# Optimization experiments

Hardware: AMD Instinct MI355X
Metric: run time of the kernel (lower is better)

## Reference

```python
"""Four-layer hybrid decoder trunk (Griffin-style parallel gated merge).

Each layer:
  h = RMSNorm(x)
  z = h @ W_in  -> [q | k | v (3 dilation groups x 8 heads x 64) | ssm input (512) | gate_attn (D) | gate_ssm (D)]
  A = dilated causal sliding-window attention (LongNet mixture of dilations, QK-norm, NoPE),
      groups combined per head slot by their softmax denominators, projected 512 -> D
  S = S5 complex-diagonal SSM (32 groups of 16 channels, 64 complex states each, ZOH),
      Re(C x) + D u, GELU, GLU whose two projections map 512 -> D
  x = x + (sigmoid(gate_attn) * A + sigmoid(gate_ssm) * S) @ W_out
  x = x + SwiGLU(RMSNorm(x))
Input x: (BATCH, SEQ, D_MODEL) float32; output: (BATCH, SEQ, D_MODEL).
"""
import math
import jax, jax.numpy as jnp
from jax import lax


D_MODEL = 1024
BATCH = 2
SEQ = 8192
DEPTH = 4

HEAD_DIM = 64
HEADS_PER_GROUP = D_MODEL // 2 // HEAD_DIM
ATTN_PATTERN = ((128, 1), (512, 4), (2048, 16))
N_ATTN_GROUPS = len(ATTN_PATTERN)
ATTN_WIDTH = HEADS_PER_GROUP * HEAD_DIM
QKV_GROUP_WIDTH = N_ATTN_GROUPS * ATTN_WIDTH
BLK = 128
SSM_WIDTH = D_MODEL // 2
SSM_GROUP = 16
SSM_GROUPS = SSM_WIDTH // SSM_GROUP
SSM_STATE = 64
DT_MIN = 1e-3
DT_MAX = 1e-1
D_FF = ((8 * D_MODEL + 3 * 256 - 1) // (3 * 256)) * 256
EPS = 1e-6
IN_COLS = 3 * QKV_GROUP_WIDTH + SSM_WIDTH + 2 * D_MODEL
SPLIT_POINTS = (QKV_GROUP_WIDTH, 2 * QKV_GROUP_WIDTH, 3 * QKV_GROUP_WIDTH,
                3 * QKV_GROUP_WIDTH + SSM_WIDTH, 3 * QKV_GROUP_WIDTH + SSM_WIDTH + D_MODEL)


def rms_norm(t, gain):
    t32 = t.astype(jnp.float32)
    y = t32 * lax.rsqrt(jnp.mean(t32 * t32, axis=-1, keepdims=True) + EPS) * gain.astype(jnp.float32)
    return y.astype(t.dtype)


def head_rms_norm(t, gain):
    t32 = t.astype(jnp.float32)
    return t32 * lax.rsqrt(jnp.mean(t32 * t32, axis=-1, keepdims=True) + EPS) * gain.astype(jnp.float32)


def dilated_window_attention(q, k, v, window, dilation):
    """Causal attention of position t to t, t-d, t-2d, ..., t-(window//d)*d.
    q, k, v: (B, L, H, E) float32. Returns o (B, L, H, E) and log-denominator (B, L, H).
    Positions are split into d residue classes (strided gather); within each class the
    pattern is a causal band of span window//d, evaluated on 128-query blocks against
    the previous + current key block."""
    b_, L, H, E = q.shape
    span = window // dilation
    unit = dilation * BLK
    Lp = -(-L // unit) * unit
    M = Lp // dilation
    nb = M // BLK

    def to_blocks(t):
        t = jnp.pad(t, ((0, 0), (0, Lp - L), (0, 0), (0, 0)))
        t = t.reshape(b_, M, dilation, H, E).transpose(0, 2, 3, 1, 4)
        return t.reshape(b_, dilation, H, nb, BLK, E)

    def with_prev(t):
        prev = jnp.pad(t[:, :, :, :-1], ((0, 0), (0, 0), (0, 0), (1, 0), (0, 0), (0, 0)))
        return jnp.concatenate([prev, t], axis=4)

    qb = to_blocks(q)
    kw = with_prev(to_blocks(k))
    vw = with_prev(to_blocks(v))
    s = jnp.einsum('brhnqe,brhnke->brhnqk', qb, kw) * (HEAD_DIM ** -0.5)
    qi = jnp.arange(BLK)[:, None]
    ki = jnp.arange(2 * BLK)[None, :]
    dist = BLK + qi - ki
    blk = jnp.arange(nb)[:, None, None]
    mask = (dist >= 0) & (dist <= span) & (blk * BLK + ki - BLK >= 0)
    s = jnp.where(mask, s, -jnp.inf)
    m = jnp.max(s, axis=-1, keepdims=True)
    p = jnp.exp(s - m)
    denom = jnp.sum(p, axis=-1, keepdims=True)
    o = jnp.einsum('brhnqk,brhnke->brhnqe', p, vw) / denom
    lse = (m + jnp.log(denom))[..., 0]
    o = o.reshape(b_, dilation, H, M, E).transpose(0, 3, 1, 2, 4).reshape(b_, Lp, H, E)[:, :L]
    lse = lse.reshape(b_, dilation, H, M).transpose(0, 3, 1, 2).reshape(b_, Lp, H)[:, :L]
    return o, lse


def dilated_attention(q, k, v, g_q, g_k):
    b_, L, _ = q.shape
    shape = (b_, L, N_ATTN_GROUPS, HEADS_PER_GROUP, HEAD_DIM)
    q = head_rms_norm(q.reshape(shape), g_q)
    k = head_rms_norm(k.reshape(shape), g_k)
    v = v.reshape(shape).astype(jnp.float32)
    outs, lses = [], []
    for gi, (window, dilation) in enumerate(ATTN_PATTERN):
        o, lse = dilated_window_attention(q[:, :, gi], k[:, :, gi], v[:, :, gi], window, dilation)
        outs.append(o)
        lses.append(lse)
    w = jax.nn.softmax(jnp.stack(lses, axis=0), axis=0)
    out = jnp.sum(w[..., None] * jnp.stack(outs, axis=0), axis=0)
    return out.reshape(b_, L, ATTN_WIDTH)


def _complex_linear_combine(e1, e2):
    a1r, a1i, b1r, b1i = e1
    a2r, a2i, b2r, b2i = e2
    ar = a2r * a1r - a2i * a1i
    ai = a2r * a1i + a2i * a1r
    br = a2r * b1r - a2i * b1i + b2r
    bi = a2r * b1i + a2i * b1r + b2i
    return (ar, ai, br, bi)


def s5_ssm(u, lam_re, lam_im, log_dt, b_re, b_im, c_re, c_im, d_skip):
    """u: (B, L, SSM_WIDTH). Groups of 16 channels drive a 64-state complex diagonal
    system (MIMO within group). ZOH: Abar = exp(L dt), Bbar = (Abar - 1)/L * B.
    Returns Re(C x_t) + D u_t, shape (B, L, SSM_WIDTH), float32."""
    b_, L, _ = u.shape
    u = u.astype(jnp.float32)
    lr = lam_re.astype(jnp.float32)
    li = lam_im.astype(jnp.float32)
    dt = jnp.exp(log_dt.astype(jnp.float32))[:, None]
    mag = jnp.exp(lr * dt)
    ang = li * dt
    abar_re = mag * jnp.cos(ang)
    abar_im = mag * jnp.sin(ang)
    nr = abar_re - 1.0
    ni = abar_im
    den = lr * lr + li * li
    cr = ((nr * lr + ni * li) / den)[..., None]
    ci = ((ni * lr - nr * li) / den)[..., None]
    br = b_re.astype(jnp.float32)
    bi = b_im.astype(jnp.float32)
    bbar_re = cr * br - ci * bi
    bbar_im = cr * bi + ci * br
    ug = u.reshape(b_, L, SSM_GROUPS, SSM_GROUP)
    bu_re = jnp.einsum('blgc,gpc->lbgp', ug, bbar_re)
    bu_im = jnp.einsum('blgc,gpc->lbgp', ug, bbar_im)
    a_re = jnp.broadcast_to(abar_re[None, None], (L, 1, SSM_GROUPS, SSM_STATE))
    a_im = jnp.broadcast_to(abar_im[None, None], (L, 1, SSM_GROUPS, SSM_STATE))
    _, _, xr, xi = lax.associative_scan(_complex_linear_combine, (a_re, a_im, bu_re, bu_im), axis=0)
    y = (jnp.einsum('lbgp,gcp->blgc', xr, c_re.astype(jnp.float32))
         - jnp.einsum('lbgp,gcp->blgc', xi, c_im.astype(jnp.float32)))
    return y.reshape(b_, L, SSM_WIDTH) + d_skip.astype(jnp.float32) * u


def setup_inputs(seed: int = 0) -> dict:
    key = jax.random.key(seed)
    ks = jax.random.split(key, 24)
    f32 = jnp.float32

    def normal(k, shape, scale):
        return jax.random.normal(k, shape, f32) * scale

    n_idx = jnp.arange(SSM_STATE, dtype=f32)
    return {
        "x": normal(ks[0], (BATCH, SEQ, D_MODEL), 1.0),
        "g_mix": 1.0 + normal(ks[1], (DEPTH, D_MODEL), 0.02),
        "w_in": normal(ks[2], (DEPTH, D_MODEL, IN_COLS), D_MODEL ** -0.5),
        "g_q": 1.0 + normal(ks[3], (DEPTH, HEAD_DIM), 0.02),
        "g_k": 1.0 + normal(ks[4], (DEPTH, HEAD_DIM), 0.02),
        "w_attn_proj": normal(ks[5], (DEPTH, ATTN_WIDTH, D_MODEL), ATTN_WIDTH ** -0.5),
        "lambda_re": -0.5 + normal(ks[6], (DEPTH, SSM_GROUPS, SSM_STATE), 0.01),
        "lambda_im": math.pi * n_idx + normal(ks[7], (DEPTH, SSM_GROUPS, SSM_STATE), 0.01),
        "log_dt": jax.random.uniform(ks[8], (DEPTH, SSM_GROUPS), f32, math.log(DT_MIN), math.log(DT_MAX)),
        "b_re": normal(ks[9], (DEPTH, SSM_GROUPS, SSM_STATE, SSM_GROUP), (2 * SSM_GROUP) ** -0.5),
        "b_im": normal(ks[10], (DEPTH, SSM_GROUPS, SSM_STATE, SSM_GROUP), (2 * SSM_GROUP) ** -0.5),
        "c_re": normal(ks[11], (DEPTH, SSM_GROUPS, SSM_GROUP, SSM_STATE), (2 * SSM_STATE) ** -0.5),
        "c_im": normal(ks[12], (DEPTH, SSM_GROUPS, SSM_GROUP, SSM_STATE), (2 * SSM_STATE) ** -0.5),
        "d_skip": normal(ks[13], (DEPTH, SSM_WIDTH), 1.0),
        "w_glu_a": normal(ks[14], (DEPTH, SSM_WIDTH, D_MODEL), SSM_WIDTH ** -0.5),
        "w_glu_b": normal(ks[15], (DEPTH, SSM_WIDTH, D_MODEL), SSM_WIDTH ** -0.5),
        "w_out": normal(ks[16], (DEPTH, D_MODEL, D_MODEL), D_MODEL ** -0.5),
        "g_ffn": 1.0 + normal(ks[17], (DEPTH, D_MODEL), 0.02),
        "w_ffn_gate": normal(ks[18], (DEPTH, D_MODEL, D_FF), D_MODEL ** -0.5),
        "w_ffn_up": normal(ks[19], (DEPTH, D_MODEL, D_FF), D_MODEL ** -0.5),
        "w_ffn_down": normal(ks[20], (DEPTH, D_FF, D_MODEL), D_FF ** -0.5),
    }


def reference(x, g_mix, w_in, g_q, g_k, w_attn_proj, lambda_re, lambda_im, log_dt,
              b_re, b_im, c_re, c_im, d_skip, w_glu_a, w_glu_b, w_out,
              g_ffn, w_ffn_gate, w_ffn_up, w_ffn_down):
    for l in range(DEPTH):
        h = rms_norm(x, g_mix[l])
        z = h @ w_in[l]
        q, k, v, u, gate_a, gate_s = jnp.split(z, SPLIT_POINTS, axis=-1)
        a = dilated_attention(q, k, v, g_q[l], g_k[l]).astype(x.dtype)
        a_out = a @ w_attn_proj[l]
        y = s5_ssm(u, lambda_re[l], lambda_im[l], log_dt[l], b_re[l], b_im[l],
                   c_re[l], c_im[l], d_skip[l])
        y = jax.nn.gelu(y).astype(x.dtype)
        s_out = (y @ w_glu_a[l]) * jax.nn.sigmoid(y @ w_glu_b[l])
        mix = jax.nn.sigmoid(gate_a) * a_out + jax.nn.sigmoid(gate_s) * s_out
        x = x + mix @ w_out[l]
        h2 = rms_norm(x, g_ffn[l])
        x = x + (jax.nn.silu(h2 @ w_ffn_gate[l]) * (h2 @ w_ffn_up[l])) @ w_ffn_down[l]
    return x
```

## Files before the change

### kernel.hip

```cpp
#include <hip/hip_runtime.h>
#include <hip/hip_cooperative_groups.h>
#include <cstdio>
#include <cstdint>
namespace cg = cooperative_groups;

#ifndef REP_MASK
#define REP_MASK 0
#endif
#ifndef REP_PH
#define REP_PH 0
#endif
#ifndef REP_ATT
#define REP_ATT 0
#endif
#ifndef SYNC_X
#define SYNC_X 1
#endif
#define NREP(k) (((REP_MASK >> (k)) & 1) ? 2 : 1)
#ifndef MK_SINGLE
#define MK_SINGLE 1
#endif

namespace pg8 {
#define PG8_LAS __attribute__((address_space(3)))
typedef unsigned short bf16_t;
typedef short bf16x8 __attribute__((ext_vector_type(8)));
typedef float f32x4 __attribute__((ext_vector_type(4)));
typedef unsigned u32x4 __attribute__((ext_vector_type(4)));
constexpr int BM = 256, BK = 64, HALF = 128, HTB = HALF * BK * 2, STAGE_BYTES = 8 * HTB, NXCD = 8, WGM = 8;

__host__ __device__ __forceinline__ int lds_byte(int r, int c) { const int st = (r >> 4) * 2 + (c >> 5), rr = r & 15, cc = c & 31, ob = rr * 64 + cc * 2; return st * 1024 + (ob ^ (((ob >> 9) & 1) << 5)); }
__host__ __device__ __forceinline__ void stage_rc(int b, int& R, int& C) { const int st = b / 1024, sb = b % 1024, swz = sb ^ (((sb >> 9) & 1) << 5); R = (st >> 1) * 16 + swz / 64; C = (st & 1) * 32 + (swz % 64) / 2; }
__host__ __device__ __forceinline__ int perm32(int rho) { const int n = rho >> 4, i = rho & 15; return 8 * (i >> 2) + 4 * n + (i & 3); }

struct Unit { int pm, pn; };
struct Gemm { const bf16_t* A; const bf16_t* Bt; int M, N, K, lda; };

struct StaticOrder {
    int nM, nN, nwg, G, c;
    __host__ __device__ void init(int M, int N, int G_, int c_) { nM = M / BM; nN = N / BM; nwg = nM * nN; G = G_; c = c_; }
    __host__ __device__ bool next(int i, Unit& u) const {
        const long L = (long)i * G + c; if (L >= nwg) return false;
        int wgid = (int)L; { const int q = nwg / NXCD, r = nwg % NXCD, xcd = wgid % NXCD, off = wgid / NXCD; wgid = (xcd < r ? xcd * (q + 1) : r * (q + 1) + (xcd - r) * q) + off; }
        const int nig = WGM * nN, gid = wgid / nig, fm = gid * WGM, gsz = (nM - fm) < WGM ? (nM - fm) : WGM;
        u.pm = fm + ((wgid % nig) % gsz); u.pn = (wgid % nig) / gsz; return true;
    }
    __device__ __forceinline__ void a_ready(const Unit&) const {}
    __device__ __forceinline__ void done(const Unit&) const {}
};
struct PairOrder {
    StaticOrder base;
    __host__ __device__ bool next(int i, Unit& u) const { Unit b; if (!base.next(i >> 1, b)) return false; u.pm = b.pm; u.pn = 2 * b.pn + (i & 1); return true; }
    __device__ __forceinline__ void a_ready(const Unit&) const {}
    __device__ __forceinline__ void done(const Unit&) const {}
};

__device__ __forceinline__ unsigned cvt_pk_bf16(float lo, float hi) { unsigned r; asm volatile("v_cvt_pk_bf16_f32 %0, %1, %2" : "=v"(r) : "v"(lo), "v"(hi)); return r; }
__device__ __forceinline__ float bf_lo(unsigned w) { return __uint_as_float(w << 16); }
__device__ __forceinline__ float bf_hi(unsigned w) { return __uint_as_float(w & 0xffff0000u); }
__device__ __forceinline__ float sigmoidf_(float x) { return __builtin_amdgcn_rcpf(1.0f + __builtin_amdgcn_exp2f(-1.44269504089f * x)); }

__device__ __forceinline__ float row_rstd(const float* SSP, size_t row) {
    const f32x4* p = (const f32x4*)(SSP + row * 16); const f32x4 a = p[0], b = p[1], c = p[2], d = p[3];
    const float ss = ((a[0] + a[1]) + (a[2] + a[3])) + ((b[0] + b[1]) + (b[2] + b[3])) + ((c[0] + c[1]) + (c[2] + c[3])) + ((d[0] + d[1]) + (d[2] + d[3]));
    return rsqrtf(ss * (1.0f / 1024.0f) + 1e-6f);
}
struct EpiZ {
    static constexpr bool PERM = true, AFTER_DRAIN = false;
    bf16_t* QH; bf16_t* UG; const float* SS; const PG8_LAS float* rst; int pbase;
    __device__ __forceinline__ void operator()(const f32x4 (&acc)[2][2][4][2], const Unit& u, int wr, int wc, int fr, int fq) const {
        const int row0 = u.pm * BM + wr * 64 + fr;
        float rs[2][4];
#pragma unroll
        for (int ai = 0; ai < 2; ++ai)
#pragma unroll
            for (int m = 0; m < 4; ++m) { const int rr = row0 + ai * HALF + m * 16, rl = rr - pbase; rs[ai][m] = ((unsigned)rl < 2048u) ? rst[rl] : row_rstd(SS, (size_t)rr); }
        if (u.pn < 18) {
            const int which = u.pn / 6, colt = (u.pn % 6) * 256;
#pragma unroll
            for (int bj = 0; bj < 2; ++bj) { const int col = colt + bj * HALF + wc * 32 + 8 * fq, gi = col >> 9, h = (col >> 6) & 7, e = col & 63, dsh = 2 * gi;
#pragma unroll
                for (int ai = 0; ai < 2; ++ai)
#pragma unroll
                    for (int m = 0; m < 4; ++m) { const int row = row0 + ai * HALF + m * 16, b = row >> 13, t = row & 8191, idx = ((t & ((1 << dsh) - 1)) << (13 - dsh)) + (t >> dsh);
                        const f32x4 v0 = acc[ai][bj][m][0] * rs[ai][m], v1 = acc[ai][bj][m][1] * rs[ai][m];
                        u32x4 w; w.x = cvt_pk_bf16(v0[0], v0[1]); w.y = cvt_pk_bf16(v0[2], v0[3]); w.z = cvt_pk_bf16(v1[0], v1[1]); w.w = cvt_pk_bf16(v1[2], v1[3]);
                        *(u32x4*)(QH + ((((size_t)(which * 2 + b) * 3 + gi) * 8 + h) * 8192 + idx) * 64 + e) = w; } }
        } else {
            const int col0 = (u.pn - 18) * BM + wc * 32 + 8 * fq; const bool sg = u.pn >= 20;
#pragma unroll
            for (int ai = 0; ai < 2; ++ai)
#pragma unroll
                for (int m = 0; m < 4; ++m) { bf16_t* rowp = UG + (size_t)(row0 + ai * HALF + m * 16) * 2560 + col0;
#pragma unroll
                    for (int bj = 0; bj < 2; ++bj) { f32x4 v0 = acc[ai][bj][m][0] * rs[ai][m], v1 = acc[ai][bj][m][1] * rs[ai][m];
                        if (sg) {
#pragma unroll
                            for (int j = 0; j < 4; ++j) { v0[j] = sigmoidf_(v0[j]); v1[j] = sigmoidf_(v1[j]); } }
                        u32x4 w; w.x = cvt_pk_bf16(v0[0], v0[1]); w.y = cvt_pk_bf16(v0[2], v0[3]); w.z = cvt_pk_bf16(v1[0], v1[1]); w.w = cvt_pk_bf16(v1[2], v1[3]);
                        *(u32x4*)(rowp + bj * HALF) = w; } }
        }
    }
};
struct EpiGate1 {
    static constexpr bool PERM = true, AFTER_DRAIN = false;
    bf16_t* O; int ldc; const bf16_t* G; int ldg;
    __device__ __forceinline__ void operator()(const f32x4 (&acc)[2][2][4][2], const Unit& u, int wr, int wc, int fr, int fq) const {
        const int row0 = u.pm * BM + wr * 64 + fr, col0 = u.pn * BM + wc * 32 + 8 * fq;
#pragma unroll
        for (int ai = 0; ai < 2; ++ai)
#pragma unroll
            for (int m = 0; m < 4; ++m) { const size_t r = (size_t)(row0 + ai * HALF + m * 16);
#pragma unroll
                for (int bj = 0; bj < 2; ++bj) { const f32x4 v0 = acc[ai][bj][m][0], v1 = acc[ai][bj][m][1];
                    const u32x4 g = *(const u32x4*)(G + r * ldg + col0 + bj * HALF);
                    u32x4 w; w.x = cvt_pk_bf16(v0[0] * bf_lo(g.x), v0[1] * bf_hi(g.x)); w.y = cvt_pk_bf16(v0[2] * bf_lo(g.y), v0[3] * bf_hi(g.y));
                    w.z = cvt_pk_bf16(v1[0] * bf_lo(g.z), v1[1] * bf_hi(g.z)); w.w = cvt_pk_bf16(v1[2] * bf_lo(g.w), v1[3] * bf_hi(g.w));
                    *(u32x4*)(O + r * ldc + col0 + bj * HALF) = w; }
                asm volatile("" ::: "memory"); }
    }
};
struct EpiGlu {
    static constexpr bool PERM = true, AFTER_DRAIN = false;
    bf16_t* O; int ldc; const bf16_t* G; int ldg;
    __device__ __forceinline__ void operator()(const f32x4 (&acc)[2][2][4][2], const Unit& u, int wr, int wc, int fr, int fq) const {
        const int row0 = u.pm * BM + wr * 64 + fr, col0 = u.pn * HALF + wc * 32 + 8 * fq;
#pragma unroll
        for (int ai = 0; ai < 2; ++ai)
#pragma unroll
            for (int m = 0; m < 4; ++m) { const size_t r = (size_t)(row0 + ai * HALF + m * 16);
                const u32x4 g = *(const u32x4*)(G + r * ldg + col0); const u32x4 t = *(const u32x4*)(O + r * ldc + col0);
                const f32x4 a0 = acc[ai][0][m][0], a1 = acc[ai][0][m][1], b0 = acc[ai][1][m][0], b1 = acc[ai][1][m][1];
                u32x4 w;
                w.x = cvt_pk_bf16(bf_lo(t.x) + bf_lo(g.x) * a0[0] * sigmoidf_(b0[0]), bf_hi(t.x) + bf_hi(g.x) * a0[1] * sigmoidf_(b0[1]));
                w.y = cvt_pk_bf16(bf_lo(t.y) + bf_lo(g.y) * a0[2] * sigmoidf_(b0[2]), bf_hi(t.y) + bf_hi(g.y) * a0[3] * sigmoidf_(b0[3]));
                w.z = cvt_pk_bf16(bf_lo(t.z) + bf_lo(g.z) * a1[0] * sigmoidf_(b1[0]), bf_hi(t.z) + bf_hi(g.z) * a1[1] * sigmoidf_(b1[1]));
                w.w = cvt_pk_bf16(bf_lo(t.w) + bf_lo(g.w) * a1[2] * sigmoidf_(b1[2]), bf_hi(t.w) + bf_hi(g.w) * a1[3] * sigmoidf_(b1[3]));
                *(u32x4*)(O + r * ldc + col0) = w; asm volatile("" ::: "memory"); }
    }
};
struct EpiSwiglu {
    static constexpr bool PERM = true, AFTER_DRAIN = false;
    bf16_t* O; int ldc; const float* SS; const PG8_LAS float* rst; int pbase;
    __device__ __forceinline__ void operator()(const f32x4 (&acc)[2][2][4][2], const Unit& u, int wr, int wc, int fr, int fq) const {
        const int row0 = u.pm * BM + wr * 64 + fr, col0 = u.pn * HALF + wc * 32 + 8 * fq;
#pragma unroll
        for (int ai = 0; ai < 2; ++ai)
#pragma unroll
            for (int m = 0; m < 4; ++m) { const size_t r = (size_t)(row0 + ai * HALF + m * 16);
                const int rl = (int)r - pbase; const float rs = ((unsigned)rl < 2048u) ? rst[rl] : row_rstd(SS, r);
                const f32x4 a0 = acc[ai][0][m][0] * rs, a1 = acc[ai][0][m][1] * rs, b0 = acc[ai][1][m][0] * rs, b1 = acc[ai][1][m][1] * rs;
                u32x4 w;
                w.x = cvt_pk_bf16(a0[0] * sigmoidf_(a0[0]) * b0[0], a0[1] * sigmoidf_(a0[1]) * b0[1]);
                w.y = cvt_pk_bf16(a0[2] * sigmoidf_(a0[2]) * b0[2], a0[3] * sigmoidf_(a0[3]) * b0[3]);
                w.z = cvt_pk_bf16(a1[0] * sigmoidf_(a1[0]) * b1[0], a1[1] * sigmoidf_(a1[1]) * b1[1]);
                w.w = cvt_pk_bf16(a1[2] * sigmoidf_(a1[2]) * b1[2], a1[3] * sigmoidf_(a1[3]) * b1[3]);
                *(u32x4*)(O + r * ldc + col0) = w; }
    }
};
struct EpiResid {
    static constexpr bool PERM = false, AFTER_DRAIN = false;
    const float* R; float* C; int ldc; bf16_t* XB; float* SS;
    __device__ __forceinline__ void operator()(const f32x4 (&acc)[2][2][4][2], const Unit& u, int wr, int wc, int fr, int fq) const {
        const int row0 = u.pm * BM + wr * 64 + fr, col0 = u.pn * BM + wc * 32 + 4 * fq;
#pragma unroll
        for (int ai = 0; ai < 2; ++ai)
#pragma unroll
            for (int m = 0; m < 4; ++m) { const int row = row0 + ai * HALF + m * 16; const size_t off = (size_t)row * ldc + col0; float ss = 0.f;
#pragma unroll
                for (int bj = 0; bj < 2; ++bj)
#pragma unroll
                    for (int n = 0; n < 2; ++n) { const f32x4 rv = *(const f32x4*)(R + off + bj * HALF + n * 16); const f32x4 o = acc[ai][bj][m][n] + rv; *(f32x4*)(C + off + bj * HALF + n * 16) = o;
                        ss += (o[0] * o[0] + o[1] * o[1]) + (o[2] * o[2] + o[3] * o[3]);
                        unsigned w0 = cvt_pk_bf16(o[0], o[1]), w1 = cvt_pk_bf16(o[2], o[3]); typedef unsigned u32x2_ __attribute__((ext_vector_type(2))); *(u32x2_*)(XB + off + bj * HALF + n * 16) = (u32x2_){w0, w1}; }
                ss += __shfl_xor(ss, 16); ss += __shfl_xor(ss, 32);
                if (fq == 0) SS[(size_t)row * 16 + u.pn * 4 + wc] = ss;
                asm volatile("" ::: "memory"); }
    }
};

template <class Epi, class Sched, bool ALIGN_EPI = false, bool SP2 = false>
__device__ __forceinline__ void gemm_phase(PG8_LAS unsigned char* lds, const int tid, const Gemm g, const Sched& S, const Epi& E) {
    const int wid = __builtin_amdgcn_readfirstlane(tid >> 6), lane = tid & 63, wr = wid >> 2, wc = wid & 3, fr = lane & 15, fq = lane >> 4;
    const int K = g.K, nt = K / BK, lda = g.lda;
    unsigned voffA[2], voffB[2];
#pragma unroll
    for (int i = 0; i < 2; ++i) { int R, C; stage_rc(tid * 16 + i * 8192, R, C); const int Rb = Epi::PERM ? ((R & ~31) + perm32(R & 31)) : R;
        voffA[i] = (unsigned)(R * lda + C) * 2u; voffB[i] = (unsigned)(Rb * K + C) * 2u; }
    const size_t kstep = (size_t)(BK * 2);
    const size_t hA = (size_t)HALF * lda * 2, hB = (size_t)HALF * K * 2;
    const size_t tA = 2 * hA, tB = 2 * hB;
    const unsigned ldsw = (unsigned)wid * 1024u;
    const int aoff = lds_byte(wr * 64 + fr, fq * 8), boff = lds_byte(wc * 32 + fr, fq * 8);
#define PG8_SA(b, h) (((b) * 2 + (h)) * HTB)
#define PG8_SB(b, h) ((4 + (b) * 2 + (h)) * HTB)
#define PG8_STAGE(bufoff, gbase, voff) do { _Pragma("unroll") for (int _i = 0; _i < 2; ++_i) \
        __builtin_amdgcn_global_load_lds((const unsigned*)((const char*)(gbase) + (voff)[_i]), (PG8_LAS unsigned*)(lds + (bufoff) + ldsw + _i * 8192), 16, 0, 0); } while (0)
#define PG8_LDA(dst, b, h) do { _Pragma("unroll") for (int m = 0; m < 4; ++m) _Pragma("unroll") for (int k = 0; k < 2; ++k) dst[m][k] = *(const PG8_LAS bf16x8*)(lds + PG8_SA(b, h) + aoff + m * 2048 + k * 1024); } while (0)
#define PG8_LDB(dst, b, h) do { _Pragma("unroll") for (int n = 0; n < 2; ++n) _Pragma("unroll") for (int k = 0; k < 2; ++k) dst[n][k] = *(const PG8_LAS bf16x8*)(lds + PG8_SB(b, h) + boff + n * 2048 + k * 1024); } while (0)
#define PG8_MMA(ai, bj, At, Bt) do { __builtin_amdgcn_s_setprio(1); _Pragma("unroll") for (int m = 0; m < 4; ++m) _Pragma("unroll") for (int n = 0; n < 2; ++n) _Pragma("unroll") for (int k = 0; k < 2; ++k) \
        acc[ai][bj][m][n] = __builtin_amdgcn_mfma_f32_16x16x32_bf16(Bt[n][k], At[m][k], acc[ai][bj][m][n], 0, 0, 0); __builtin_amdgcn_s_setprio(0); } while (0)
#define PG8_WAIT_V(n) asm volatile("s_waitcnt vmcnt(" #n ")" ::: "memory")
#define PG8_WAIT_L(n) asm volatile("s_waitcnt lgkmcnt(" #n ")" ::: "memory")
#define PG8_BAR __builtin_amdgcn_s_barrier()
#define PG8_SCHED __builtin_amdgcn_sched_barrier(0)
    Unit cur, nxt; int ui = 0;
    if (!S.next(0, cur)) return;
    f32x4 acc[2][2][4][2];
#pragma unroll
    for (int a = 0; a < 2; ++a)
#pragma unroll
        for (int b = 0; b < 2; ++b)
#pragma unroll
            for (int m = 0; m < 4; ++m)
#pragma unroll
                for (int n = 0; n < 2; ++n) acc[a][b][m][n] = (f32x4){0.f, 0.f, 0.f, 0.f};
    bf16x8 At[4][2], B0[2][2], B1[2][2];
    const char* cA = (const char*)g.A + (size_t)cur.pm * tA; const char* cB = (const char*)g.Bt + (size_t)cur.pn * tB;
    S.a_ready(cur);
    if constexpr (SP2) {
        PG8_STAGE(PG8_SB(0, 0), cB, voffB); PG8_STAGE(PG8_SB(0, 1), cB + hB, voffB); PG8_STAGE(PG8_SA(0, 0), cA, voffA); PG8_STAGE(PG8_SA(0, 1), cA + hA, voffA);
        if (wr == 1) PG8_BAR;
        PG8_WAIT_V(2); PG8_BAR;
        PG8_STAGE(PG8_SB(1, 0), cB + kstep, voffB); PG8_STAGE(PG8_SA(1, 0), cA + kstep, voffA); PG8_STAGE(PG8_SB(1, 1), cB + hB + kstep, voffB);
        PG8_WAIT_V(6); PG8_BAR;
    } else {
        PG8_STAGE(PG8_SB(0, 0), cB, voffB); PG8_STAGE(PG8_SA(0, 0), cA, voffA); PG8_STAGE(PG8_SB(0, 1), cB + hB, voffB); PG8_STAGE(PG8_SA(0, 1), cA + hA, voffA);
        if (wr == 1) PG8_BAR;
        PG8_WAIT_V(4); PG8_BAR;
        PG8_STAGE(PG8_SB(1, 0), cB + kstep, voffB); PG8_STAGE(PG8_SA(1, 0), cA + kstep, voffA); PG8_STAGE(PG8_SB(1, 1), cB + hB + kstep, voffB);
        PG8_WAIT_V(6); PG8_BAR;
    }
    for (;;) {
        const bool has_next = S.next(ui + 1, nxt);
        const char* nA = has_next ? (const char*)g.A + (size_t)nxt.pm * tA : cA; const char* nB = has_next ? (const char*)g.Bt + (size_t)nxt.pn * tB : cB;
        for (int t = 0; t < nt; t += 2) {
            const bool last = (t == nt - 2);
            const char* a1 = cA + (size_t)(t + 1) * kstep;
            const char* a2 = last ? nA : cA + (size_t)(t + 2) * kstep; const char* b2 = last ? nB : cB + (size_t)(t + 2) * kstep;
            const char* a3 = a2 + kstep; const char* b3 = b2 + kstep;
            if (last && has_next) S.a_ready(nxt);
            if constexpr (SP2) {
            PG8_LDB(B0, 0, 0); PG8_LDB(B1, 0, 1); PG8_SCHED; PG8_LDA(At, 0, 0); PG8_STAGE(PG8_SA(1, 1), a1 + hA, voffA);
            PG8_WAIT_V(8); PG8_WAIT_L(0); PG8_BAR; PG8_MMA(0, 0, At, B0); PG8_MMA(0, 1, At, B1); PG8_BAR; PG8_SCHED;
            PG8_LDA(At, 0, 1); PG8_STAGE(PG8_SB(0, 0), b2, voffB); PG8_STAGE(PG8_SB(0, 1), b2 + hB, voffB); PG8_STAGE(PG8_SA(0, 0), a2, voffA);
            PG8_WAIT_V(8); PG8_WAIT_L(0); PG8_BAR; PG8_MMA(1, 0, At, B0); PG8_MMA(1, 1, At, B1); PG8_BAR; PG8_SCHED;
            PG8_LDB(B0, 1, 0); PG8_LDB(B1, 1, 1); PG8_SCHED; PG8_LDA(At, 1, 0); PG8_STAGE(PG8_SA(0, 1), a2 + hA, voffA);
            PG8_WAIT_V(8); PG8_WAIT_L(0); PG8_BAR; PG8_MMA(0, 0, At, B0); PG8_MMA(0, 1, At, B1); PG8_BAR; PG8_SCHED;
            PG8_LDA(At, 1, 1); PG8_STAGE(PG8_SB(1, 0), b3, voffB); PG8_STAGE(PG8_SB(1, 1), b3 + hB, voffB); PG8_STAGE(PG8_SA(1, 0), a3, voffA);
            PG8_WAIT_V(8); PG8_WAIT_L(0); PG8_BAR; PG8_MMA(1, 0, At, B0); PG8_MMA(1, 1, At, B1); PG8_BAR; PG8_SCHED;
            } else {
            PG8_LDB(B0, 0, 0); PG8_SCHED; PG8_LDA(At, 0, 0); PG8_STAGE(PG8_SA(1, 1), a1 + hA, voffA);
            PG8_WAIT_L(8); PG8_BAR; PG8_WAIT_L(0); PG8_MMA(0, 0, At, B0); PG8_BAR; PG8_SCHED;
            PG8_LDB(B1, 0, 1); PG8_STAGE(PG8_SB(0, 0), b2, voffB);
            PG8_BAR; PG8_WAIT_L(0); PG8_MMA(0, 1, At, B1); PG8_BAR;
            PG8_LDA(At, 0, 1); PG8_STAGE(PG8_SA(0, 0), a2, voffA);
            PG8_BAR; PG8_WAIT_L(0); PG8_MMA(1, 0, At, B0); PG8_BAR; PG8_SCHED;
            PG8_STAGE(PG8_SB(0, 1), b2 + hB, voffB);
            PG8_WAIT_V(6); PG8_BAR; PG8_MMA(1, 1, At, B1); PG8_BAR;
            PG8_LDB(B0, 1, 0); PG8_SCHED; PG8_LDA(At, 1, 0); PG8_STAGE(PG8_SA(0, 1), a2 + hA, voffA);
            PG8_WAIT_L(8); PG8_BAR; PG8_WAIT_L(0); PG8_MMA(0, 0, At, B0); PG8_BAR; PG8_SCHED;
            PG8_LDB(B1, 1, 1); PG8_STAGE(PG8_SB(1, 0), b3, voffB);
            PG8_BAR; PG8_WAIT_L(0); PG8_MMA(0, 1, At, B1); PG8_BAR;
            PG8_LDA(At, 1, 1); PG8_STAGE(PG8_SA(1, 0), a3, voffA);
            PG8_BAR; PG8_WAIT_L(0); PG8_MMA(1, 0, At, B0); PG8_BAR; PG8_SCHED;
            PG8_STAGE(PG8_SB(1, 1), b3 + hB, voffB);
            PG8_WAIT_V(6); PG8_BAR; PG8_MMA(1, 1, At, B1); PG8_BAR;
            }
        }
        if constexpr (ALIGN_EPI) { if (wr == 0) PG8_BAR; }
        if constexpr (!Epi::AFTER_DRAIN) { E(acc, cur, wr, wc, fr, fq); S.done(cur); }
        if (!has_next) break;
#pragma unroll
        for (int a = 0; a < 2; ++a)
#pragma unroll
            for (int b = 0; b < 2; ++b)
#pragma unroll
                for (int m = 0; m < 4; ++m)
#pragma unroll
                    for (int n = 0; n < 2; ++n) acc[a][b][m][n] = (f32x4){0.f, 0.f, 0.f, 0.f};
        cur = nxt; cA = nA; cB = nB; ++ui;
        if constexpr (ALIGN_EPI) { if (wr == 1) PG8_BAR; }
    }
    PG8_WAIT_V(0);
    if constexpr (!ALIGN_EPI) { if (wr == 0) PG8_BAR; }
    PG8_BAR;
#undef PG8_SA
#undef PG8_SB
#undef PG8_STAGE
#undef PG8_LDA
#undef PG8_LDB
#undef PG8_MMA
#undef PG8_WAIT_V
#undef PG8_WAIT_L
#undef PG8_BAR
#undef PG8_SCHED
}
}

typedef unsigned short bf16;
typedef short bf16x8 __attribute__((ext_vector_type(8)));
typedef float f32x4 __attribute__((ext_vector_type(4)));
typedef unsigned u32x4 __attribute__((ext_vector_type(4)));
typedef unsigned u32x2 __attribute__((ext_vector_type(2)));
#define LAS __attribute__((address_space(3)))

constexpr int NWAVES = 8, NTHR = 512;
constexpr int DM = 1024, SEQ = 8192, MTOK = 16384, DEPTH = 4;
constexpr int INC = 7168, DFF = 2816, AW = 512;
constexpr int COL_Q = 0, COL_K = 1536, COL_V = 3072, COL_U = 4608, COL_GA = 5120, COL_GS = 6144;
constexpr int UGP = 2560;
constexpr int TC = 32, NCH = MTOK / TC  , CHB = SEQ / TC  ;
constexpr float EPS = 1e-6f;

constexpr size_t OFF_IN = 0, OFF_P = 7340032, OFF_GLU = 7864320, OFF_OUT = 8912896, OFF_GU = 9961472, OFF_DN = 15728640, LAYER_W = 18612224;
constexpr size_t MiB = 1u << 20;
constexpr size_t WS_SS1 = 65536, WS_SS2 = 131072;
constexpr size_t WS_WB = 1 * MiB, WS_Z = 143 * MiB, WS_ACT = 367 * MiB, WS_Y = 399 * MiB, WS_LSE = 415 * MiB, WS_TAB = 417 * MiB, TAB_STRIDE = 9 * MiB,
                 WS_S = 435 * MiB, WS_XP = 443 * MiB, WS_END = 447 * MiB;
constexpr size_t TB_KT = 0, TB_AT = 768 * 1024, TB_E = 1 * MiB, TB_P = 5 * MiB;
static_assert(WS_WB + 4 * LAYER_W * 2 <= WS_Z && WS_Z + (size_t)MTOK * INC * 2 <= WS_ACT, "ws map");
constexpr int LDS_BYTES = 147456;

struct Args { const float* in[21]; float* out; unsigned char* ws; int ph_lo, ph_hi; };

__device__ __forceinline__ unsigned f2bf(float f) { unsigned u = __float_as_uint(f); return (u + 0x7fffu + ((u >> 16) & 1u)) >> 16; }
__device__ __forceinline__ unsigned pk2(float lo, float hi) { unsigned r; asm("v_cvt_pk_bf16_f32 %0, %1, %2" : "=v"(r) : "v"(lo), "v"(hi)); return r; }
__device__ __forceinline__ float bflo(unsigned w) { return __uint_as_float(w << 16); }
__device__ __forceinline__ float bfhi(unsigned w) { return __uint_as_float(w & 0xffff0000u); }
__device__ __forceinline__ float wave_sum(float v) {
#pragma unroll
    for (int o = 1; o < 64; o <<= 1) v += __shfl_xor(v, o);
    return v;
}

__device__ __forceinline__ void transpose_item(const float* W, int K, int N, bf16* WT, int il_off, float* scr, int item, int lane, const float* gk = nullptr) {
    const int nblk = N / 32, kb = item / nblk, nb = item % nblk, k0 = 64 * kb, n0 = 32 * nb;
#pragma unroll 8
    for (int i = 0; i < 32; ++i) { const int kk = 2 * i + (lane >> 5); float v = W[(size_t)(k0 + kk) * N + n0 + (lane & 31)]; if (gk) v *= gk[k0 + kk]; scr[kk * 33 + (lane & 31)] = v; }
    __builtin_amdgcn_s_waitcnt(0xc07f); asm volatile("" ::: "memory");
    const int drow = (il_off < 0) ? n0 : (n0 / 128) * 256 + il_off + (n0 % 128);
    const int c = lane & 7;
#pragma unroll
    for (int j = 0; j < 4; ++j) { const int n = (lane >> 3) + 8 * j; const float* s = scr + (8 * c) * 33 + n;
        u32x4 o; o.x = pk2(s[0 * 33], s[1 * 33]); o.y = pk2(s[2 * 33], s[3 * 33]); o.z = pk2(s[4 * 33], s[5 * 33]); o.w = pk2(s[6 * 33], s[7 * 33]);
        *(u32x4*)(WT + (size_t)(drow + n) * K + k0 + 8 * c) = o; }
    __builtin_amdgcn_s_waitcnt(0xc07f); asm volatile("" ::: "memory");
}
__device__ __forceinline__ void phase_weights(const Args& a, int zero, bf16* WB, float* ldsf, int gw, int ngw, int wave, int lane) {
    float* scr = ldsf + wave * 4096;
    constexpr int PER_LAYER = 9088;
    for (int it = gw; it < DEPTH * PER_LAYER; it += ngw) {
        const int l = it / PER_LAYER; int r = it % PER_LAYER; bf16* wl = WB + (size_t)l * LAYER_W;
        if (r < 3584) { transpose_item(a.in[2 + zero] + (size_t)l * DM * INC, DM, INC, wl + OFF_IN, -1, scr, r, lane, a.in[1 + zero] + l * DM); continue; } r -= 3584;
        if (r < 256) { transpose_item(a.in[5 + zero] + (size_t)l * AW * DM, AW, DM, wl + OFF_P, -1, scr, r, lane); continue; } r -= 256;
        if (r < 256) { transpose_item(a.in[14 + zero] + (size_t)l * AW * DM, AW, DM, wl + OFF_GLU, 0, scr, r, lane); continue; } r -= 256;
        if (r < 256) { transpose_item(a.in[15 + zero] + (size_t)l * AW * DM, AW, DM, wl + OFF_GLU, 128, scr, r, lane); continue; } r -= 256;
        if (r < 512) { transpose_item(a.in[16 + zero] + (size_t)l * DM * DM, DM, DM, wl + OFF_OUT, -1, scr, r, lane); continue; } r -= 512;
        if (r < 1408) { transpose_item(a.in[18 + zero] + (size_t)l * DM * DFF, DM, DFF, wl + OFF_GU, 0, scr, r, lane, a.in[17 + zero] + l * DM); continue; } r -= 1408;
        if (r < 1408) { transpose_item(a.in[19 + zero] + (size_t)l * DM * DFF, DM, DFF, wl + OFF_GU, 128, scr, r, lane, a.in[17 + zero] + l * DM); continue; } r -= 1408;
        transpose_item(a.in[20 + zero] + (size_t)l * DFF * DM, DFF, DM, wl + OFF_DN, -1, scr, r, lane);
    }
}

__device__ __forceinline__ void phase_xprep(const float* x, bf16* out, float* SS, int gw, int ngw, int lane) {
    for (int m = gw; m < MTOK; m += ngw) {
        const f32x4* xr = (const f32x4*)(x + (size_t)m * DM) + lane;
        f32x4 v[4]; float s = 0.f;
#pragma unroll
        for (int j = 0; j < 4; ++j) { v[j] = xr[64 * j]; s += (v[j].x * v[j].x + v[j].y * v[j].y) + (v[j].z * v[j].z + v[j].w * v[j].w); }
        s = wave_sum(s);
        u32x2* o8 = (u32x2*)(out + (size_t)m * DM) + lane;
#pragma unroll
        for (int j = 0; j < 4; ++j) { u32x2 w; w.x = pk2(v[j].x, v[j].y); w.y = pk2(v[j].z, v[j].w); o8[64 * j] = w; }
        if (lane < 16) SS[(size_t)m * 16 + lane] = (lane == 0) ? s : 0.f;
    }
}

__device__ __forceinline__ void ssm_pre_item(const Args& a, int zero, int l, int g, unsigned char* tab, float* L, int tid) {
    float* pw = L; float* bb = L + 4224; float* cc = L + 6272;
    const float* lam_re = a.in[6 + zero] + (size_t)(l * 32 + g) * 64; const float* lam_im = a.in[7 + zero] + (size_t)(l * 32 + g) * 64;
    const float* b_re = a.in[9 + zero] + (size_t)(l * 32 + g) * 1024; const float* b_im = a.in[10 + zero] + (size_t)(l * 32 + g) * 1024;
    const float* c_re = a.in[11 + zero] + (size_t)(l * 32 + g) * 1024; const float* c_im = a.in[12 + zero] + (size_t)(l * 32 + g) * 1024;
    const float ldt = a.in[8 + zero][l * 32 + g];
    const double INV_2PI = 0.15915494309189533577, TWO_PI = 6.283185307179586476925;
    float brv[2], biv[2], crv[2], civ[2], lrv[5], liv[5];
#pragma unroll
    for (int q = 0; q < 2; ++q) { const int i = tid + NTHR * q; brv[q] = b_re[i]; biv[q] = b_im[i]; crv[q] = c_re[i]; civ[q] = c_im[i]; }
#pragma unroll
    for (int q = 0; q < 5; ++q) { const int i = tid + NTHR * q, p = i & 63; lrv[q] = lam_re[p]; liv[q] = lam_im[p]; }
    const float dt = expf(ldt);
#pragma unroll
    for (int q = 0; q < 2; ++q) { const int i = tid + NTHR * q, p = i >> 4; const float lr = lam_re[p], li = lam_im[p];
        const double angle = (double)li * (double)dt; const double rr = angle - TWO_PI * rint(angle * INV_2PI);
        float sn, cs; sincosf((float)rr, &sn, &cs); const float mag = expf(lr * dt);
        const float nr = mag * cs - 1.0f, ni = mag * sn, den = lr * lr + li * li;
        const float cr = (nr * lr + ni * li) / den, ci = (ni * lr - nr * li) / den;
        bb[i * 2] = cr * brv[q] - ci * biv[q]; bb[i * 2 + 1] = cr * biv[q] + ci * brv[q];
        cc[i * 2] = crv[q]; cc[i * 2 + 1] = civ[q]; }
#pragma unroll
    for (int q = 0; q < 5; ++q) { const int i = tid + NTHR * q; if (i < 33 * 64) { const int j = i >> 6;
        const double angle = (double)liv[q] * (double)dt * (double)j; const double rr = angle - TWO_PI * rint(angle * INV_2PI);
        float sn, cs; sincosf((float)rr, &sn, &cs); const float mag = expf(lrv[q] * dt * (float)j);
        pw[i * 2] = mag * cs; pw[i * 2 + 1] = mag * sn; } }
    __syncthreads();
    bf16* KT = (bf16*)(tab + TB_KT) + (size_t)g * 32 * 256; bf16* E = (bf16*)(tab + TB_E) + (size_t)g * 128 * 512; bf16* P = (bf16*)(tab + TB_P) + (size_t)g * 512 * 128;
    float* AT = (float*)(tab + TB_AT) + g * 128;
    { const int j = tid >> 4, c = tid & 15; float acc16[16];
#pragma unroll
      for (int q = 0; q < 16; ++q) acc16[q] = 0.f;
      for (int p = 0; p < 64; ++p) { const float Cr = cc[(c * 64 + p) * 2], Ci = cc[(c * 64 + p) * 2 + 1], wr_ = pw[(j * 64 + p) * 2], wi_ = pw[(j * 64 + p) * 2 + 1];
          const float tr = Cr * wr_ - Ci * wi_, ti = Cr * wi_ + Ci * wr_; const f32x4* b4 = (const f32x4*)(bb + p * 32);
#pragma unroll
          for (int q = 0; q < 8; ++q) { const f32x4 bv = b4[q]; acc16[2 * q] += tr * bv.x - ti * bv.y; acc16[2 * q + 1] += tr * bv.z - ti * bv.w; } }
      u32x4 o0, o1; o0.x = pk2(acc16[0], acc16[1]); o0.y = pk2(acc16[2], acc16[3]); o0.z = pk2(acc16[4], acc16[5]); o0.w = pk2(acc16[6], acc16[7]);
      o1.x = pk2(acc16[8], acc16[9]); o1.y = pk2(acc16[10], acc16[11]); o1.z = pk2(acc16[12], acc16[13]); o1.w = pk2(acc16[14], acc16[15]);
      *(u32x4*)(KT + (size_t)tid * 16) = o0; *(u32x4*)(KT + (size_t)tid * 16 + 8) = o1; }
    for (int i8 = tid; i8 < 128 * 64; i8 += NTHR) { const int row = i8 >> 6, k8 = i8 & 63, p = row & 63, s_ = k8 >> 1, c0 = (k8 & 1) * 8, j = 31 - s_;
        const float wr_ = pw[(j * 64 + p) * 2], wi_ = pw[(j * 64 + p) * 2 + 1]; const f32x4* b4 = (const f32x4*)(bb + (p * 16 + c0) * 2); float v[8];
#pragma unroll
        for (int q = 0; q < 4; ++q) { const f32x4 bv = b4[q];
            v[2 * q] = (row < 64) ? (wr_ * bv.x - wi_ * bv.y) : (wr_ * bv.y + wi_ * bv.x); v[2 * q + 1] = (row < 64) ? (wr_ * bv.z - wi_ * bv.w) : (wr_ * bv.w + wi_ * bv.z); }
        u32x4 o; o.x = pk2(v[0], v[1]); o.y = pk2(v[2], v[3]); o.z = pk2(v[4], v[5]); o.w = pk2(v[6], v[7]);
        *(u32x4*)(E + (size_t)i8 * 8) = o; }
    for (int i8 = tid; i8 < 512 * 16; i8 += NTHR) { const int row = i8 >> 4, q0 = (i8 & 15) * 8, p0 = q0 & 63, t = row >> 4, c = row & 15, j = t + 1;
        const f32x4* c4 = (const f32x4*)(cc + (c * 64 + p0) * 2); const f32x4* w4 = (const f32x4*)(pw + (j * 64 + p0) * 2); float v[8];
#pragma unroll
        for (int q = 0; q < 4; ++q) { const f32x4 cv = c4[q], wv = w4[q];
            v[2 * q] = (q0 < 64) ? (cv.x * wv.x - cv.y * wv.y) : -(cv.x * wv.y + cv.y * wv.x); v[2 * q + 1] = (q0 < 64) ? (cv.z * wv.z - cv.w * wv.w) : -(cv.z * wv.w + cv.w * wv.z); }
        u32x4 o; o.x = pk2(v[0], v[1]); o.y = pk2(v[2], v[3]); o.z = pk2(v[4], v[5]); o.w = pk2(v[6], v[7]);
        *(u32x4*)(P + (size_t)i8 * 8) = o; }
    if (tid < 64) { AT[tid] = pw[(32 * 64 + tid) * 2]; AT[64 + tid] = pw[(32 * 64 + tid) * 2 + 1]; }
    __syncthreads();
}

constexpr int QP = 72, VP = 272;
constexpr int LQ_OFF = 0, LK_OFF = 128 * QP * 2, LV_OFF = LK_OFF + 256 * QP * 2;
constexpr size_t QPLANE = (size_t)2 * 3 * 8 * 8192 * 64;
struct AttnItem { int gi, h, b, n; size_t qrow0; };
__device__ __forceinline__ AttnItem attn_decode(int item) {
    AttnItem A; int it = item; const int rn = it & 63; it >>= 6; A.h = it & 7; it >>= 3; A.gi = it % 3; A.b = it / 3;
    const int dsh = 2 * A.gi, nbsh = 6 - dsh; const int r = rn >> nbsh; A.n = rn & ((1 << nbsh) - 1);
    A.qrow0 = ((size_t)(A.b * 3 + A.gi) * 8 + A.h) * 8192 + (size_t)r * (8192 >> dsh) + 128 * A.n;
    return A;
}
__device__ __forceinline__ void attn_load(const AttnItem& A, const bf16* QH, int tid, u32x4 (&qv)[2], u32x4 (&kv)[4], u32x4 (&vv)[4]) {
    const bf16* qp = QH + A.qrow0 * 64 + tid * 8;
#pragma unroll
    for (int rd = 0; rd < 2; ++rd) qv[rd] = *(const u32x4*)(qp + rd * 4096);
#pragma unroll
    for (int rd = 0; rd < 4; ++rd) {
        if (A.n > 0 || rd >= 2) { const bf16* p = qp + QPLANE + (rd - 2) * 4096; kv[rd] = *(const u32x4*)p; vv[rd] = *(const u32x4*)(p + QPLANE); }
        else { kv[rd] = (u32x4){0u, 0u, 0u, 0u}; vv[rd] = (u32x4){0u, 0u, 0u, 0u}; } }
}
__device__ __forceinline__ void attn_stage(const float* gq, const float* gk, unsigned char* lds, int tid, const u32x4 (&qv)[2], const u32x4 (&kv)[4], const u32x4 (&vv)[4]) {
    asm volatile("" : "+v"(tid));
    bf16* Qs = (bf16*)(lds + LQ_OFF); bf16* Ks = (bf16*)(lds + LK_OFF); bf16* Vt = (bf16*)(lds + LV_OFF);
    const int chunk = tid & 7, rowi = tid >> 3;
    float gqv[8], gkv[8];
#pragma unroll
    for (int i = 0; i < 8; ++i) { gqv[i] = gq[chunk * 8 + i] * 0.125f; gkv[i] = gk[chunk * 8 + i]; }
#pragma unroll
    for (int rd = 0; rd < 2; ++rd) { float f[8]; f[0] = bflo(qv[rd].x); f[1] = bfhi(qv[rd].x); f[2] = bflo(qv[rd].y); f[3] = bfhi(qv[rd].y); f[4] = bflo(qv[rd].z); f[5] = bfhi(qv[rd].z); f[6] = bflo(qv[rd].w); f[7] = bfhi(qv[rd].w);
        float ss = 0.f;
#pragma unroll
        for (int i = 0; i < 8; ++i) ss += f[i] * f[i];
        ss += __shfl_xor(ss, 1); ss += __shfl_xor(ss, 2); ss += __shfl_xor(ss, 4);
        const float rs = 1.0f / sqrtf(ss * (1.f / 64.f) + EPS);
        u32x4 w; w.x = pk2(f[0] * rs * gqv[0], f[1] * rs * gqv[1]); w.y = pk2(f[2] * rs * gqv[2], f[3] * rs * gqv[3]); w.z = pk2(f[4] * rs * gqv[4], f[5] * rs * gqv[5]); w.w = pk2(f[6] * rs * gqv[6], f[7] * rs * gqv[7]);
        *(u32x4*)(Qs + (rowi + 64 * rd) * QP + chunk * 8) = w; }
#pragma unroll
    for (int rd = 0; rd < 4; ++rd) { float f[8]; f[0] = bflo(kv[rd].x); f[1] = bfhi(kv[rd].x); f[2] = bflo(kv[rd].y); f[3] = bfhi(kv[rd].y); f[4] = bflo(kv[rd].z); f[5] = bfhi(kv[rd].z); f[6] = bflo(kv[rd].w); f[7] = bfhi(kv[rd].w);
        float ss = 0.f;
#pragma unroll
        for (int i = 0; i < 8; ++i) ss += f[i] * f[i];
        ss += __shfl_xor(ss, 1); ss += __shfl_xor(ss, 2); ss += __shfl_xor(ss, 4);
        const float rs = 1.0f / sqrtf(ss * (1.f / 64.f) + EPS);
        u32x4 w; w.x = pk2(f[0] * rs * gkv[0], f[1] * rs * gkv[1]); w.y = pk2(f[2] * rs * gkv[2], f[3] * rs * gkv[3]); w.z = pk2(f[4] * rs * gkv[4], f[5] * rs * gkv[5]); w.w = pk2(f[6] * rs * gkv[6], f[7] * rs * gkv[7]);
        const int ki = rowi + 64 * rd;
        *(u32x4*)(Ks + ki * QP + chunk * 8) = w;
        bf16* vp = Vt + (chunk * 8) * VP + (ki ^ (chunk << 2));
        vp[0 * VP] = (bf16)(vv[rd].x & 0xffffu); vp[1 * VP] = (bf16)(vv[rd].x >> 16); vp[2 * VP] = (bf16)(vv[rd].y & 0xffffu); vp[3 * VP] = (bf16)(vv[rd].y >> 16);
        vp[4 * VP] = (bf16)(vv[rd].z & 0xffffu); vp[5 * VP] = (bf16)(vv[rd].z >> 16); vp[6 * VP] = (bf16)(vv[rd].w & 0xffffu); vp[7 * VP] = (bf16)(vv[rd].w >> 16); }
}
__device__ __forceinline__ void attn_compute(const AttnItem& A, bf16* QH, float* LSE, unsigned char* lds, int tid) {
    asm volatile("" : "+v"(tid));
    const bf16* Qs = (const bf16*)(lds + LQ_OFF); const bf16* Ks = (const bf16*)(lds + LK_OFF); const bf16* Vt = (const bf16*)(lds + LV_OFF);
    const int n = A.n;
    const int w = tid >> 6, lane = tid & 63, fr = lane & 15, fq = lane >> 4, kt0 = w & ~1;
    bf16x8 qf[2];
#pragma unroll
    for (int kk = 0; kk < 2; ++kk) qf[kk] = *(const bf16x8*)(Qs + (16 * w + fr) * QP + 32 * kk + 8 * fq);
    f32x4 s[10];
#pragma unroll
    for (int t = 0; t < 10; ++t) { s[t] = (f32x4){0.f, 0.f, 0.f, 0.f};
#pragma unroll
        for (int kk = 0; kk < 2; ++kk) { const bf16x8 kf = *(const bf16x8*)(Ks + (16 * (kt0 + t) + fr) * QP + 32 * kk + 8 * fq); s[t] = __builtin_amdgcn_mfma_f32_16x16x32_bf16(kf, qf[kk], s[t], 0, 0, 0); }
        if (t & 1) __builtin_amdgcn_sched_barrier(0); }
    const int qi = 16 * w + fr; float mx = -INFINITY;
    const int dbase = 16 * (kt0 - w) + 4 * fq - fr, kbase = 16 * kt0 + 4 * fq - ((n > 0) ? 0 : 128);
#pragma unroll
    for (int t = 0; t < 10; ++t)
#pragma unroll
        for (int j = 0; j < 4; ++j) { const int dlt = dbase + 16 * t + j; const int bad = (dlt | (128 - dlt) | (kbase + 16 * t + j)) >> 31;
            s[t][j] += __int_as_float(bad & (int)0xff800000); mx = fmaxf(mx, s[t][j]); }
    mx = fmaxf(mx, __shfl_xor(mx, 16)); mx = fmaxf(mx, __shfl_xor(mx, 32));
    float sum = 0.f;
#pragma unroll
    for (int t = 0; t < 10; ++t)
#pragma unroll
        for (int j = 0; j < 4; ++j) { const float p = __builtin_amdgcn_exp2f((s[t][j] - mx) * 1.44269504089f); s[t][j] = p; sum += p; }
    sum += __shfl_xor(sum, 16); sum += __shfl_xor(sum, 32);
    f32x4 o[4];
#pragma unroll
    for (int dt = 0; dt < 4; ++dt) o[dt] = (f32x4){0.f, 0.f, 0.f, 0.f};
#pragma unroll
    for (int jj = 0; jj < 5; ++jj) {
        u32x4 pw; pw.x = pk2(s[2 * jj][0], s[2 * jj][1]); pw.y = pk2(s[2 * jj][2], s[2 * jj][3]); pw.z = pk2(s[2 * jj + 1][0], s[2 * jj + 1][1]); pw.w = pk2(s[2 * jj + 1][2], s[2 * jj + 1][3]);
        const bf16x8 pf = __builtin_bit_cast(bf16x8, pw);
#pragma unroll
        for (int dt = 0; dt < 4; ++dt) { const int dd = 16 * dt + fr, sw = ((dd >> 3) & 7) << 2, kb = 32 * (kt0 / 2 + jj) + 4 * fq;
            const bf16* vr = Vt + dd * VP;
            const u32x2 lo = *(const u32x2*)(vr + (kb ^ sw)), hi = *(const u32x2*)(vr + ((kb + 16) ^ sw)); u32x4 vw; vw.x = lo.x; vw.y = lo.y; vw.z = hi.x; vw.w = hi.y;
            o[dt] = __builtin_amdgcn_mfma_f32_16x16x32_bf16(__builtin_bit_cast(bf16x8, vw), pf, o[dt], 0, 0, 0); }
        __builtin_amdgcn_sched_barrier(0); }
    const float inv = 1.0f / sum;
    const size_t prow = A.qrow0 + qi;
    bf16* op = QH + prow * 64 + 4 * fq;
#pragma unroll
    for (int dt = 0; dt < 4; ++dt) { u32x2 w2; w2.x = pk2(o[dt][0] * inv, o[dt][1] * inv); w2.y = pk2(o[dt][2] * inv, o[dt][3] * inv); *(u32x2*)(op + 16 * dt) = w2; }
    if (fq == 0) LSE[prow] = mx + logf(sum);
}

__device__ __forceinline__ void ssm_s1_item(int item, const bf16* Z, unsigned char* ws, const unsigned char* tab, int tid) {
    const int g = item >> 3, mt = item & 7, w = tid >> 6, lane = tid & 63, fr = lane & 15, fq = lane >> 4, sub = w & 3, nh = w >> 2;
    const int chunk = 64 * mt + 16 * sub + fr;
    const bf16* E = (const bf16*)(tab + TB_E) + (size_t)g * 128 * 512; float* S = (float*)(ws + WS_S);
    const bf16* up = Z + ((size_t)chunk * TC + (fq >> 1)) * UGP + 16 * g + 8 * (fq & 1);
    const bf16* ep = E + (size_t)(64 * nh + fr) * 512 + 8 * fq;
    f32x4 acc[4];
#pragma unroll
    for (int nt = 0; nt < 4; ++nt) acc[nt] = (f32x4){0.f, 0.f, 0.f, 0.f};
#pragma unroll 4
    for (int ks = 0; ks < 16; ++ks) {
        const bf16x8 uf = *(const bf16x8*)(up + (size_t)(2 * ks) * UGP);
#pragma unroll
        for (int nt = 0; nt < 4; ++nt) { const bf16x8 ef = *(const bf16x8*)(ep + (size_t)(16 * nt) * 512 + 32 * ks); acc[nt] = __builtin_amdgcn_mfma_f32_16x16x32_bf16(ef, uf, acc[nt], 0, 0, 0); }
    }
#pragma unroll
    for (int nt = 0; nt < 4; ++nt) *(f32x4*)(S + ((size_t)chunk * 32 + g) * 128 + 64 * nh + 16 * nt + 4 * fq) = acc[nt];
}

__device__ __forceinline__ void ssm_carry_item(int item, unsigned char* ws, const unsigned char* tab, float* L, int tid) {
    const int b = item >> 5, g = item & 31;
    const float* S = (const float*)(ws + WS_S); bf16* XP = (bf16*)(ws + WS_XP); const float* AT = (const float*)(tab + TB_AT) + g * 128;
#pragma unroll 4
    for (int i = 0; i < 16; ++i) { const int idx = i * NTHR + tid, k = idx >> 5, q4 = idx & 31;
        *(f32x4*)(L + k * 128 + 4 * q4) = *(const f32x4*)(S + ((size_t)(b * CHB + k) * 32 + g) * 128 + 4 * q4); }
    __syncthreads();
    if (tid < 64) {
        const int p = tid; const float ar = AT[p], ai = AT[64 + p]; float xr = 0.f, xi = 0.f;
        bf16* xo = XP + ((size_t)(b * CHB) * 32 + g) * 128 + p;
#pragma unroll 8
        for (int k = 0; k < CHB; ++k) {
            xo[(size_t)k * 32 * 128] = (bf16)f2bf(xr); xo[(size_t)k * 32 * 128 + 64] = (bf16)f2bf(xi);
            const float sr = L[k * 128 + p], si = L[k * 128 + 64 + p];
            const float nr = ar * xr - ai * xi + sr, ni = ar * xi + ai * xr + si; xr = nr; xi = ni;
        }
    }
    __syncthreads();
}

__device__ __forceinline__ void phase_merge(const bf16* QH, bf16* Aout, const float* LSE, int vt, int nvt) {
    for (int i = vt; i < MTOK * 64; i += nvt) { const int row = i >> 6, h = (i >> 3) & 7, ch = i & 7, b = row >> 13, t = row & 8191;
        const size_t r0 = ((size_t)(b * 3 + 0) * 8 + h) * 8192 + t;
        const size_t r1 = ((size_t)(b * 3 + 1) * 8 + h) * 8192 + ((t & 3) << 11) + (t >> 2);
        const size_t r2 = ((size_t)(b * 3 + 2) * 8 + h) * 8192 + ((t & 15) << 9) + (t >> 4);
        const float l0 = LSE[r0], l1 = LSE[r1], l2 = LSE[r2];
        const float mx = fmaxf(l0, fmaxf(l1, l2)); float w0 = expf(l0 - mx), w1 = expf(l1 - mx), w2 = expf(l2 - mx); const float inv = 1.0f / (w0 + w1 + w2); w0 *= inv; w1 *= inv; w2 *= inv;
        const u32x4 a0 = *(const u32x4*)(QH + r0 * 64 + ch * 8), a1 = *(const u32x4*)(QH + r1 * 64 + ch * 8), a2 = *(const u32x4*)(QH + r2 * 64 + ch * 8);
        u32x4 o;
        o.x = pk2(w0 * bflo(a0.x) + w1 * bflo(a1.x) + w2 * bflo(a2.x), w0 * bfhi(a0.x) + w1 * bfhi(a1.x) + w2 * bfhi(a2.x));
        o.y = pk2(w0 * bflo(a0.y) + w1 * bflo(a1.y) + w2 * bflo(a2.y), w0 * bfhi(a0.y) + w1 * bfhi(a1.y) + w2 * bfhi(a2.y));
        o.z = pk2(w0 * bflo(a0.z) + w1 * bflo(a1.z) + w2 * bflo(a2.z), w0 * bfhi(a0.z) + w1 * bfhi(a1.z) + w2 * bfhi(a2.z));
        o.w = pk2(w0 * bflo(a0.w) + w1 * bflo(a1.w) + w2 * bflo(a2.w), w0 * bfhi(a0.w) + w1 * bfhi(a1.w) + w2 * bfhi(a2.w));
        *(u32x4*)(Aout + (size_t)row * AW + h * 64 + ch * 8) = o; }
}

__device__ __forceinline__ float gelu_tanh(float y) { const float z = 1.5957691216f * (y + 0.044715f * y * y * y); return y * __builtin_amdgcn_rcpf(1.0f + __builtin_amdgcn_exp2f(-1.44269504089f * z)); }
__device__ __forceinline__ void ssm_s3_item(int item, const float* dskip, const bf16* Z, bf16* Y, unsigned char* ws, const unsigned char* tab, int tid) {
    const int g = item >> 3, mt = item & 7, w = tid >> 6, lane = tid & 63, fr = lane & 15, fq = lane >> 4;
    const bf16* KT = (const bf16*)(tab + TB_KT) + (size_t)g * 32 * 256; const bf16* P = (const bf16*)(tab + TB_P) + (size_t)g * 512 * 128; const bf16* XP = (const bf16*)(ws + WS_XP);
    const float* dsk = dskip + g * 16 + 4 * fq;
    const float d0 = dsk[0], d1 = dsk[1], d2 = dsk[2], d3 = dsk[3];
    const int chunk0 = 64 * mt + fr;
    const int shalf = fq >> 1, c20 = 8 * (fq & 1);
#pragma unroll 1
    for (int ti = 0; ti < 4; ++ti) {
        const int t = (ti == 0) ? w : (ti == 1) ? 15 - w : (ti == 2) ? 16 + w : 31 - w;
        f32x4 acc[4];
#pragma unroll
        for (int mi = 0; mi < 4; ++mi) acc[mi] = (f32x4){0.f, 0.f, 0.f, 0.f};
        const int nks = (t >> 1) + 1;
#pragma unroll 2
        for (int ks = 0; ks < nks; ++ks) {
            const int s = 2 * ks + shalf, lag = t - s;
            bf16x8 wf = (bf16x8){0, 0, 0, 0, 0, 0, 0, 0};
            if (lag >= 0) wf = *(const bf16x8*)(KT + (size_t)lag * 256 + fr * 16 + c20);
#pragma unroll
            for (int mi = 0; mi < 4; ++mi) { const bf16x8 uf = *(const bf16x8*)(Z + ((size_t)(chunk0 + 16 * mi) * TC + s) * UGP + 16 * g + c20);
                acc[mi] = __builtin_amdgcn_mfma_f32_16x16x32_bf16(wf, uf, acc[mi], 0, 0, 0); }
        }
#pragma unroll
        for (int k2 = 0; k2 < 4; ++k2) {
            const bf16x8 wf = *(const bf16x8*)(P + (size_t)(t * 16 + fr) * 128 + 32 * k2 + 8 * fq);
#pragma unroll
            for (int mi = 0; mi < 4; ++mi) { const bf16x8 xf = *(const bf16x8*)(XP + ((size_t)(chunk0 + 16 * mi) * 32 + g) * 128 + 32 * k2 + 8 * fq);
                acc[mi] = __builtin_amdgcn_mfma_f32_16x16x32_bf16(wf, xf, acc[mi], 0, 0, 0); }
        }
#pragma unroll
        for (int mi = 0; mi < 4; ++mi) { const size_t tok = (size_t)(chunk0 + 16 * mi) * TC + t;
            const u32x2 uu = *(const u32x2*)(Z + tok * UGP + 16 * g + 4 * fq);
            const float y0 = acc[mi][0] + d0 * bflo(uu.x), y1 = acc[mi][1] + d1 * bfhi(uu.x), y2 = acc[mi][2] + d2 * bflo(uu.y), y3 = acc[mi][3] + d3 * bfhi(uu.y);
            u32x2 o; o.x = pk2(gelu_tanh(y0), gelu_tanh(y1)); o.y = pk2(gelu_tanh(y2), gelu_tanh(y3));
            *(u32x2*)(Y + tok * AW + 16 * g + 4 * fq) = o; }
    }
}


#define XB_TMO      128
#define XB_XCNT(j)  (256  + 64 * (j))
#define XB_XSUB(j)  (1280 + 64 * (j))
#define XB_XGEN(j)  (2304 + 64 * (j))
#define XB_TOP      3328
#define XB_TOPGEN   3392
#define XCD_BAR_WORDS 3456
#define XB_SPIN_CAP (1u << 20)
__device__ __forceinline__ unsigned xb_ld(unsigned* p)              { return __hip_atomic_load(p, __ATOMIC_RELAXED, __HIP_MEMORY_SCOPE_AGENT); }
__device__ __forceinline__ unsigned xb_add(unsigned* p, unsigned v) { return __hip_atomic_fetch_add(p, v, __ATOMIC_RELAXED, __HIP_MEMORY_SCOPE_AGENT); }
__device__ __forceinline__ unsigned xb_xcc_id() { return (unsigned)__builtin_amdgcn_s_getreg((3 << 11) | 20) & 0xFu; }
#define XB_SPIN(cond, bar) do { unsigned _sp = 0; while (cond) { __builtin_amdgcn_s_sleep(1); \
    if ((++_sp & 255u) == 0u) { if (xb_ld(&(bar)[XB_TMO])) break; if (_sp > XB_SPIN_CAP) { atomicAdd(&(bar)[XB_TMO], 1u); break; } } } } while (0)
struct XcdBarrier { unsigned* bar; unsigned x; volatile LAS unsigned* st; };
__device__ __forceinline__ XcdBarrier xcd_barrier_post(unsigned* bar, volatile LAS unsigned* st) {
    XcdBarrier b; b.bar = bar; b.x = xb_xcc_id(); b.st = st;
    if (threadIdx.x == 0) (void)xb_add(&bar[XB_XCNT(b.x)], 1u);
    return b;
}
__device__ __forceinline__ void xcd_barrier_complete(unsigned* bar, unsigned x, unsigned& nloc, unsigned& nx) {
    const unsigned G = gridDim.x * gridDim.y * gridDim.z;
    unsigned sum, cnt, mine, sp = 0u;
    for (;;) {
        sum = 0u; cnt = 0u; mine = 0u;
#pragma unroll
        for (unsigned j = 0; j < 16; ++j) { const unsigned c = xb_ld(&bar[XB_XCNT(j)]); sum += c; cnt += (c > 0u) ? 1u : 0u; mine = (j == x) ? c : mine; }
        if (sum == G) break;
        __builtin_amdgcn_s_sleep(1);
        if ((++sp & 255u) == 0u) { if (xb_ld(&bar[XB_TMO])) break; if (sp > XB_SPIN_CAP) { atomicAdd(&bar[XB_TMO], 1u); break; } }
    }
    nloc = mine > 0u ? mine : 1u; nx = cnt > 0u ? cnt : 1u;
}
__device__ __forceinline__ void xcd_barrier(const XcdBarrier& b) {
    asm volatile("s_waitcnt vmcnt(0)" ::: "memory");
    __syncthreads();
    if (threadIdx.x == 0) {
        unsigned* bar = b.bar;
        __builtin_amdgcn_s_waitcnt(0);
        unsigned nloc = b.st[0], nx = b.st[1];
        if (nloc == 0u) { xcd_barrier_complete(bar, b.x, nloc, nx); b.st[0] = nloc; b.st[1] = nx; }
        const unsigned old = xb_add(&bar[XB_XSUB(b.x)], 1u);
        const unsigned gen = old / nloc;
        if (old + 1u == (gen + 1u) * nloc) {
            __builtin_amdgcn_fence(__ATOMIC_RELEASE, "agent");
            asm volatile("s_waitcnt vmcnt(0)" ::: "memory");
            const unsigned og = xb_add(&bar[XB_TOP], 1u);
            const unsigned tg = og / nx;
            if (og + 1u == (tg + 1u) * nx) xb_add(&bar[XB_TOPGEN], 1u);
            else XB_SPIN(xb_ld(&bar[XB_TOPGEN]) == tg, bar);
            __builtin_amdgcn_fence(__ATOMIC_ACQUIRE, "agent");
            xb_add(&bar[XB_XGEN(b.x)], 1u);
            asm volatile("s_waitcnt vmcnt(0)" ::: "memory");
        } else {
            XB_SPIN(xb_ld(&bar[XB_XGEN(b.x)]) == gen, bar);
            __builtin_amdgcn_fence(__ATOMIC_ACQUIRE, "agent");
            asm volatile("s_waitcnt vmcnt(0)" ::: "memory");
        }
    }
    __syncthreads();
}

constexpr int KPL = 8, N_PHASES = 1 + KPL * DEPTH;
__global__ void __launch_bounds__(NTHR, 2) mega_fwd(Args a) {
    extern __shared__ __attribute__((aligned(16))) unsigned char lds[];
    cg::grid_group grid = cg::this_grid();
    LAS unsigned char* ldsl = (LAS unsigned char*)lds;
    volatile LAS unsigned* bst = (volatile LAS unsigned*)(ldsl + 131072);
    if (threadIdx.x < 2) bst[threadIdx.x] = 0u;
    __syncthreads();
    XcdBarrier xbar; xbar.bar = (unsigned*)a.ws; xbar.x = 0; xbar.st = bst;
    if (a.ph_hi - a.ph_lo > 1) xbar = xcd_barrier_post((unsigned*)a.ws, bst);
    int prep = 0;
    for (int ph = a.ph_lo; ph < a.ph_hi; ++ph) {
        int zero; asm volatile("s_mov_b32 %0, 0" : "=s"(zero));
        int tid = threadIdx.x; asm volatile("" : "+v"(tid));
        const int lane = tid & 63, wave = __builtin_amdgcn_readfirstlane(tid >> 6);
        const int G = (int)gridDim.x + zero, bx = (int)blockIdx.x + zero;
        const int gw = bx * NWAVES + wave, ngw = G * NWAVES;
        unsigned char* ws = a.ws + zero; float* outp = a.out + zero;
        bf16* WB = (bf16*)(ws + WS_WB); bf16* QH = (bf16*)(ws + WS_Z); bf16* UG = (bf16*)(ws + WS_Z + 144 * MiB); bf16* AK = QH + QPLANE; bf16* ACT = (bf16*)(ws + WS_ACT); bf16* Y = (bf16*)(ws + WS_Y); float* LSE = (float*)(ws + WS_LSE);
        bf16* MIX = QH;
        float* SS1 = (float*)(ws + WS_S); float* SS2 = (float*)(ws + WS_S + MiB);
        if (ph == 0) {
            for (int rep = 0; rep < NREP(15); ++rep) phase_weights(a, zero, WB, (float*)lds, gw, ngw, wave, lane);
            __syncthreads();
            for (int rep = 0; rep < NREP(12); ++rep) {
            for (int g = bx; g < 32; g += G) ssm_pre_item(a, zero, 0, g, ws + WS_TAB, (float*)lds, tid);
            phase_xprep(a.in[zero], ACT, SS2, gw, ngw, lane); }
        } else {
            const int l = (ph - 1) / KPL, k = (ph - 1) % KPL;
            const bf16* wl = WB + (size_t)l * LAYER_W;
            const float* xin = (l == 0) ? a.in[zero] : outp;
            unsigned char* tab = ws + WS_TAB + (size_t)(l & 1) * TAB_STRIDE;
            if (k == 0) {
                pg8::Gemm gm{ACT, wl + OFF_IN, MTOK, INC, DM, DM}; pg8::StaticOrder S; S.init(MTOK, INC, G, bx);
                PG8_LAS float* rst = (PG8_LAS float*)(ldsl + 131088); int pbase = 0;
                { pg8::Unit u0; if (S.next(0, u0)) { pbase = (u0.pm & ~7) * 256; for (int i = tid; i < 2048; i += NTHR) rst[i] = pg8::row_rstd(SS2, (size_t)(pbase + i)); } }
                __syncthreads();
                pg8::EpiZ E{QH, UG, SS2, rst, pbase};
                pg8::gemm_phase<pg8::EpiZ, pg8::StaticOrder, true, true>(ldsl, tid, gm, S, E);
            } else if (k == 1) {
                const float* gq = a.in[3 + zero] + l * 64; const float* gk = a.in[4 + zero] + l * 64;
                u32x4 qv[2], kv[4], vv[4];
#pragma unroll
                for (int i = 0; i < 4; ++i) { qv[i & 1] = (u32x4){0u, 0u, 0u, 0u}; kv[i] = (u32x4){0u, 0u, 0u, 0u}; vv[i] = (u32x4){0u, 0u, 0u, 0u}; }
                for (int arep = 0; arep < (REP_ATT ? 2 : 1); ++arep) {
                bf16* OD = (REP_ATT && arep == 0) ? ACT : QH;
                if (bx < 3072) { const AttnItem A0 = attn_decode(bx); attn_load(A0, QH, tid, qv, kv, vv); }
                for (int it = bx; it < 3072; it += G) {
                    const AttnItem A = attn_decode(it);
                    attn_stage(gq, gk, lds, tid, qv, kv, vv);
                    __builtin_amdgcn_sched_barrier(0);
                    __syncthreads();
                    if (it + G < 3072) { const AttnItem An = attn_decode(it + G); attn_load(An, QH, tid, qv, kv, vv); }
                    __builtin_amdgcn_sched_barrier(0);
                    attn_compute(A, OD, LSE, lds, tid);
                    __builtin_amdgcn_sched_barrier(0);
                    __syncthreads();
                }
                }
                for (int it = bx; it < 256; it += G) for (int rep = 0; rep < NREP(2); ++rep) ssm_s1_item(it, UG, ws, tab, tid);
            } else if (k == 2) {
                if (G >= 256) {
                    if (bx < 64) { for (int rep = 0; rep < NREP(3); ++rep) ssm_carry_item(bx, ws, tab, (float*)lds, tid); }
                    else if (bx < 96) { if (l + 1 < DEPTH) for (int rep = 0; rep < NREP(11); ++rep) ssm_pre_item(a, zero, l + 1, bx - 64, ws + WS_TAB + (size_t)((l + 1) & 1) * TAB_STRIDE, (float*)lds, tid); }
                    else { for (int rep = 0; rep < NREP(10); ++rep) phase_merge(QH, AK, LSE, (bx - 96) * NTHR + tid, (G - 96) * NTHR); }
                } else {
                    for (int it = bx; it < 64; it += G) ssm_carry_item(it, ws, tab, (float*)lds, tid);
                    if (l + 1 < DEPTH) for (int g = bx; g < 32; g += G) ssm_pre_item(a, zero, l + 1, g, ws + WS_TAB + (size_t)((l + 1) & 1) * TAB_STRIDE, (float*)lds, tid);
                    phase_merge(QH, AK, LSE, bx * NTHR + tid, G * NTHR);
                }
            } else if (k == 3) {
                const float* dskip = a.in[13 + zero] + l * 512;
                for (int rep = 0; rep < NREP(4); ++rep) for (int it = bx; it < 256; it += G) ssm_s3_item(it, dskip, UG, Y, ws, tab, tid);
            } else if (k == 4) {
                { pg8::Gemm gm{AK, wl + OFF_P, MTOK, DM, AW, AW}; pg8::StaticOrder S; S.init(MTOK, DM, G, bx);
                  pg8::EpiGate1 E{MIX, DM, UG + 512, UGP};
                  pg8::gemm_phase<pg8::EpiGate1, pg8::StaticOrder, true, true>(ldsl, tid, gm, S, E); }
                { pg8::Gemm gm{Y, wl + OFF_GLU, MTOK, 2 * DM, AW, AW}; pg8::PairOrder S; S.base.init(MTOK, DM, G, bx);
                  pg8::EpiGlu E{MIX, DM, UG + 1536, UGP};
                  pg8::gemm_phase<pg8::EpiGlu, pg8::PairOrder, true, true>(ldsl, tid, gm, S, E); }
            } else if (k == 5) {
                pg8::Gemm gm{MIX, wl + OFF_OUT, MTOK, DM, DM, DM}; pg8::StaticOrder S; S.init(MTOK, DM, G, bx);
                pg8::EpiResid E{xin, outp, DM, ACT, SS1};
                pg8::gemm_phase<pg8::EpiResid, pg8::StaticOrder, true, true>(ldsl, tid, gm, S, E);
            } else if (k == 6) {
                pg8::Gemm gm{ACT, wl + OFF_GU, MTOK, 2 * DFF, DM, DM}; pg8::StaticOrder S; S.init(MTOK, 2 * DFF, G, bx);
                PG8_LAS float* rst = (PG8_LAS float*)(ldsl + 131088); int pbase = 0;
                { pg8::Unit u0; if (S.next(0, u0)) { pbase = (u0.pm & ~7) * 256; for (int i = tid; i < 2048; i += NTHR) rst[i] = pg8::row_rstd(SS1, (size_t)(pbase + i)); } }
                __syncthreads();
                pg8::EpiSwiglu E{QH, DFF, SS1, rst, pbase};
                pg8::gemm_phase<pg8::EpiSwiglu, pg8::StaticOrder, true, true>(ldsl, tid, gm, S, E);
            } else {
                pg8::Gemm gm{QH, wl + OFF_DN, MTOK, DM, DFF, DFF}; pg8::StaticOrder S; S.init(MTOK, DM, G, bx);
                pg8::EpiResid E{outp, outp, DM, ACT, SS2};
                pg8::gemm_phase<pg8::EpiResid, pg8::StaticOrder, true, true>(ldsl, tid, gm, S, E);
            }
        }
        if (REP_PH != 0 && ph > 0 && ((REP_PH >> ((ph - 1) % KPL)) & 1) && prep == 0) { prep = 1; --ph; xcd_barrier(xbar); continue; }
        prep = 0;
        if (ph + 1 < a.ph_hi) { if (ph == a.ph_lo) grid.sync(); else { for (int sx = 0; sx < SYNC_X; ++sx) xcd_barrier(xbar); } }
    }
}

extern "C" void kernel_launch(void* const* d_in, const int* in_sizes, int n_in, void* d_out, int out_size, void* d_ws, size_t ws_size, hipStream_t stream) {
    static int grid = 0;
    if (grid == 0) {
        if (n_in != 21 || in_sizes[0] != MTOK * DM || out_size != MTOK * DM || ws_size < WS_END) { fprintf(stderr, "kernel_launch: unexpected shapes / workspace (n_in %d, ws %zu)\n", n_in, ws_size); grid = -1; return; }
        int dev = 0, cus = 0, per_cu = 0;
        (void)hipGetDevice(&dev); (void)hipDeviceGetAttribute(&cus, hipDeviceAttributeMultiprocessorCount, dev);
        (void)hipFuncSetAttribute((const void*)mega_fwd, hipFuncAttributeMaxDynamicSharedMemorySize, LDS_BYTES);
        (void)hipOccupancyMaxActiveBlocksPerMultiprocessor(&per_cu, (const void*)mega_fwd, NTHR, LDS_BYTES);
        if (per_cu < 1) per_cu = 1;
        (void)hipGetLastError();
        grid = cus * per_cu;
    }
    if (grid < 0) return;
    (void)hipMemsetAsync(d_ws, 0, 16384, stream);
    Args a{};
    for (int i = 0; i < 21; ++i) a.in[i] = (const float*)d_in[i];
    a.out = (float*)d_out; a.ws = (unsigned char*)d_ws;
#if MK_SINGLE
    a.ph_lo = 0; a.ph_hi = N_PHASES;
    void* args[] = {&a};
    hipError_t e = hipLaunchCooperativeKernel((const void*)mega_fwd, dim3(grid), dim3(NTHR), args, LDS_BYTES, stream);
    if (e != hipSuccess) fprintf(stderr, "cooperative launch failed: %s (grid %d)\n", hipGetErrorString(e), grid);
#else
    for (int ph = 0; ph < N_PHASES; ++ph) { a.ph_lo = ph; a.ph_hi = ph + 1; hipLaunchKernelGGL(mega_fwd, dim3(grid), dim3(NTHR), LDS_BYTES, stream, a); }
#endif
}
```

Measured before the change: 3.827 ms.

## Store SSM input group-major and stage it through LDS in SSM stages

The Z-projection epilogue now writes the 512-wide SSM input into a separate group-major buffer (16 channels contiguous per group), so the gate buffer shrinks to 2048 columns. The SSM s1 and s3 stages stage that tile, plus the carry state and kernel table, into LDS with coalesced loads instead of strided global reads, and they hoist the E and P fragments into registers. The attention loop is double-buffered with two register prefetch sets, some sched_barriers are dropped, and the bf16 pack becomes a builtin conversion instead of inline asm. The aim is less scattered global traffic and better overlap, at the cost of extra LDS use, extra barriers and higher register pressure.

```diff
diff --git a/kernel.hip b/kernel.hip
--- a/kernel.hip
+++ b/kernel.hip
@@ -55,7 +55,8 @@
     __device__ __forceinline__ void done(const Unit&) const {}
 };
 
-__device__ __forceinline__ unsigned cvt_pk_bf16(float lo, float hi) { unsigned r; asm volatile("v_cvt_pk_bf16_f32 %0, %1, %2" : "=v"(r) : "v"(lo), "v"(hi)); return r; }
+typedef float f32x2c_ __attribute__((ext_vector_type(2))); typedef __bf16 bf16x2c_ __attribute__((ext_vector_type(2)));
+__device__ __forceinline__ unsigned cvt_pk_bf16(float lo, float hi) { const f32x2c_ v = {lo, hi}; const bf16x2c_ b = __builtin_convertvector(v, bf16x2c_); return __builtin_bit_cast(unsigned, b); }
 __device__ __forceinline__ float bf_lo(unsigned w) { return __uint_as_float(w << 16); }
 __device__ __forceinline__ float bf_hi(unsigned w) { return __uint_as_float(w & 0xffff0000u); }
 __device__ __forceinline__ float sigmoidf_(float x) { return __builtin_amdgcn_rcpf(1.0f + __builtin_amdgcn_exp2f(-1.44269504089f * x)); }
@@ -67,7 +68,7 @@
 }
 struct EpiZ {
     static constexpr bool PERM = true, AFTER_DRAIN = false;
-    bf16_t* QH; bf16_t* UG; const float* SS; const PG8_LAS float* rst; int pbase;
+    bf16_t* QH; bf16_t* UG; bf16_t* UH; const float* SS; const PG8_LAS float* rst; int pbase;
     __device__ __forceinline__ void operator()(const f32x4 (&acc)[2][2][4][2], const Unit& u, int wr, int wc, int fr, int fq) const {
         const int row0 = u.pm * BM + wr * 64 + fr;
         float rs[2][4];
@@ -86,17 +87,26 @@
                         const f32x4 v0 = acc[ai][bj][m][0] * rs[ai][m], v1 = acc[ai][bj][m][1] * rs[ai][m];
                         u32x4 w; w.x = cvt_pk_bf16(v0[0], v0[1]); w.y = cvt_pk_bf16(v0[2], v0[3]); w.z = cvt_pk_bf16(v1[0], v1[1]); w.w = cvt_pk_bf16(v1[2], v1[3]);
                         *(u32x4*)(QH + ((((size_t)(which * 2 + b) * 3 + gi) * 8 + h) * 8192 + idx) * 64 + e) = w; } }
+        } else if (u.pn < 20) {
+#pragma unroll
+            for (int bj = 0; bj < 2; ++bj) { const int col = (u.pn - 18) * BM + bj * HALF + wc * 32 + 8 * fq, g = col >> 4, c0 = col & 15;
+#pragma unroll
+                for (int ai = 0; ai < 2; ++ai)
+#pragma unroll
+                    for (int m = 0; m < 4; ++m) { const int row = row0 + ai * HALF + m * 16;
+                        const f32x4 v0 = acc[ai][bj][m][0] * rs[ai][m], v1 = acc[ai][bj][m][1] * rs[ai][m];
+                        u32x4 w; w.x = cvt_pk_bf16(v0[0], v0[1]); w.y = cvt_pk_bf16(v0[2], v0[3]); w.z = cvt_pk_bf16(v1[0], v1[1]); w.w = cvt_pk_bf16(v1[2], v1[3]);
+                        *(u32x4*)(UH + ((size_t)g * 16384 + row) * 16 + c0) = w; } }
         } else {
-            const int col0 = (u.pn - 18) * BM + wc * 32 + 8 * fq; const bool sg = u.pn >= 20;
+            const int col0 = (u.pn - 20) * BM + wc * 32 + 8 * fq;
 #pragma unroll
             for (int ai = 0; ai < 2; ++ai)
 #pragma unroll
-                for (int m = 0; m < 4; ++m) { bf16_t* rowp = UG + (size_t)(row0 + ai * HALF + m * 16) * 2560 + col0;
+                for (int m = 0; m < 4; ++m) { bf16_t* rowp = UG + (size_t)(row0 + ai * HALF + m * 16) * 2048 + col0;
 #pragma unroll
                     for (int bj = 0; bj < 2; ++bj) { f32x4 v0 = acc[ai][bj][m][0] * rs[ai][m], v1 = acc[ai][bj][m][1] * rs[ai][m];
-                        if (sg) {
-#pragma unroll
-                            for (int j = 0; j < 4; ++j) { v0[j] = sigmoidf_(v0[j]); v1[j] = sigmoidf_(v1[j]); } }
+#pragma unroll
+                        for (int j = 0; j < 4; ++j) { v0[j] = sigmoidf_(v0[j]); v1[j] = sigmoidf_(v1[j]); }
                         u32x4 w; w.x = cvt_pk_bf16(v0[0], v0[1]); w.y = cvt_pk_bf16(v0[2], v0[3]); w.z = cvt_pk_bf16(v1[0], v1[1]); w.w = cvt_pk_bf16(v1[2], v1[3]);
                         *(u32x4*)(rowp + bj * HALF) = w; } }
         }
@@ -309,7 +319,7 @@
 constexpr int DM = 1024, SEQ = 8192, MTOK = 16384, DEPTH = 4;
 constexpr int INC = 7168, DFF = 2816, AW = 512;
 constexpr int COL_Q = 0, COL_K = 1536, COL_V = 3072, COL_U = 4608, COL_GA = 5120, COL_GS = 6144;
-constexpr int UGP = 2560;
+constexpr int UGP = 2048;
 constexpr int TC = 32, NCH = MTOK / TC  , CHB = SEQ / TC  ;
 constexpr float EPS = 1e-6f;
 
@@ -325,7 +335,7 @@
 struct Args { const float* in[21]; float* out; unsigned char* ws; int ph_lo, ph_hi; };
 
 __device__ __forceinline__ unsigned f2bf(float f) { unsigned u = __float_as_uint(f); return (u + 0x7fffu + ((u >> 16) & 1u)) >> 16; }
-__device__ __forceinline__ unsigned pk2(float lo, float hi) { unsigned r; asm("v_cvt_pk_bf16_f32 %0, %1, %2" : "=v"(r) : "v"(lo), "v"(hi)); return r; }
+__device__ __forceinline__ unsigned pk2(float lo, float hi) { return pg8::cvt_pk_bf16(lo, hi); }
 __device__ __forceinline__ float bflo(unsigned w) { return __uint_as_float(w << 16); }
 __device__ __forceinline__ float bfhi(unsigned w) { return __uint_as_float(w & 0xffff0000u); }
 __device__ __forceinline__ float wave_sum(float v) {
@@ -466,7 +476,7 @@
 #pragma unroll
         for (int i = 0; i < 8; ++i) ss += f[i] * f[i];
         ss += __shfl_xor(ss, 1); ss += __shfl_xor(ss, 2); ss += __shfl_xor(ss, 4);
-        const float rs = 1.0f / sqrtf(ss * (1.f / 64.f) + EPS);
+        const float rs = rsqrtf(ss * (1.f / 64.f) + EPS);
         u32x4 w; w.x = pk2(f[0] * rs * gqv[0], f[1] * rs * gqv[1]); w.y = pk2(f[2] * rs * gqv[2], f[3] * rs * gqv[3]); w.z = pk2(f[4] * rs * gqv[4], f[5] * rs * gqv[5]); w.w = pk2(f[6] * rs * gqv[6], f[7] * rs * gqv[7]);
         *(u32x4*)(Qs + (rowi + 64 * rd) * QP + chunk * 8) = w; }
 #pragma unroll
@@ -475,7 +485,7 @@
 #pragma unroll
         for (int i = 0; i < 8; ++i) ss += f[i] * f[i];
         ss += __shfl_xor(ss, 1); ss += __shfl_xor(ss, 2); ss += __shfl_xor(ss, 4);
-        const float rs = 1.0f / sqrtf(ss * (1.f / 64.f) + EPS);
+        const float rs = rsqrtf(ss * (1.f / 64.f) + EPS);
         u32x4 w; w.x = pk2(f[0] * rs * gkv[0], f[1] * rs * gkv[1]); w.y = pk2(f[2] * rs * gkv[2], f[3] * rs * gkv[3]); w.z = pk2(f[4] * rs * gkv[4], f[5] * rs * gkv[5]); w.w = pk2(f[6] * rs * gkv[6], f[7] * rs * gkv[7]);
         const int ki = rowi + 64 * rd;
         *(u32x4*)(Ks + ki * QP + chunk * 8) = w;
@@ -496,7 +506,7 @@
     for (int t = 0; t < 10; ++t) { s[t] = (f32x4){0.f, 0.f, 0.f, 0.f};
 #pragma unroll
         for (int kk = 0; kk < 2; ++kk) { const bf16x8 kf = *(const bf16x8*)(Ks + (16 * (kt0 + t) + fr) * QP + 32 * kk + 8 * fq); s[t] = __builtin_amdgcn_mfma_f32_16x16x32_bf16(kf, qf[kk], s[t], 0, 0, 0); }
-        if (t & 1) __builtin_amdgcn_sched_barrier(0); }
+    }
     const int qi = 16 * w + fr; float mx = -INFINITY;
     const int dbase = 16 * (kt0 - w) + 4 * fq - fr, kbase = 16 * kt0 + 4 * fq - ((n > 0) ? 0 : 128);
 #pragma unroll
@@ -522,8 +532,7 @@
         for (int dt = 0; dt < 4; ++dt) { const int dd = 16 * dt + fr, sw = ((dd >> 3) & 7) << 2, kb = 32 * (kt0 / 2 + jj) + 4 * fq;
             const bf16* vr = Vt + dd * VP;
             const u32x2 lo = *(const u32x2*)(vr + (kb ^ sw)), hi = *(const u32x2*)(vr + ((kb + 16) ^ sw)); u32x4 vw; vw.x = lo.x; vw.y = lo.y; vw.z = hi.x; vw.w = hi.y;
-            o[dt] = __builtin_amdgcn_mfma_f32_16x16x32_bf16(__builtin_bit_cast(bf16x8, vw), pf, o[dt], 0, 0, 0); }
-        __builtin_amdgcn_sched_barrier(0); }
+            o[dt] = __builtin_amdgcn_mfma_f32_16x16x32_bf16(__builtin_bit_cast(bf16x8, vw), pf, o[dt], 0, 0, 0); } }
     const float inv = 1.0f / sum;
     const size_t prow = A.qrow0 + qi;
     bf16* op = QH + prow * 64 + 4 * fq;
@@ -532,23 +541,35 @@
     if (fq == 0) LSE[prow] = mx + logf(sum);
 }
 
-__device__ __forceinline__ void ssm_s1_item(int item, const bf16* Z, unsigned char* ws, const unsigned char* tab, int tid) {
-    const int g = item >> 3, mt = item & 7, w = tid >> 6, lane = tid & 63, fr = lane & 15, fq = lane >> 4, sub = w & 3, nh = w >> 2;
-    const int chunk = 64 * mt + 16 * sub + fr;
+constexpr int ULP = 520;
+__device__ __forceinline__ void ssm_stage_u(const bf16* UH, int g, int mt, unsigned char* lds, int tid) {
+    const bf16* src = UH + ((size_t)g * 16384 + (size_t)mt * 2048) * 16;
+    u32x4 v[8];
+#pragma unroll
+    for (int k = 0; k < 8; ++k) v[k] = *(const u32x4*)(src + (size_t)(tid + NTHR * k) * 8);
+#pragma unroll
+    for (int k = 0; k < 8; ++k) { const int i = tid + NTHR * k; *(u32x4*)(lds + (i >> 6) * (ULP * 2) + (i & 63) * 16) = v[k]; }
+}
+__device__ __forceinline__ void ssm_s1_item(int item, const bf16* UH, unsigned char* ws, const unsigned char* tab, unsigned char* lds, int tid) {
+    const int g = item >> 3, mt = item & 7, w = tid >> 6, lane = tid & 63, fr = lane & 15, fq = lane >> 4;
     const bf16* E = (const bf16*)(tab + TB_E) + (size_t)g * 128 * 512; float* S = (float*)(ws + WS_S);
-    const bf16* up = Z + ((size_t)chunk * TC + (fq >> 1)) * UGP + 16 * g + 8 * (fq & 1);
-    const bf16* ep = E + (size_t)(64 * nh + fr) * 512 + 8 * fq;
+    const bf16* ep = E + (size_t)(16 * w + fr) * 512 + 8 * fq;
+    bf16x8 ef[16];
+#pragma unroll
+    for (int ks = 0; ks < 16; ++ks) ef[ks] = *(const bf16x8*)(ep + 32 * ks);
+    ssm_stage_u(UH, g, mt, lds, tid);
+    __syncthreads();
+    const bf16* UL = (const bf16*)lds;
     f32x4 acc[4];
 #pragma unroll
-    for (int nt = 0; nt < 4; ++nt) acc[nt] = (f32x4){0.f, 0.f, 0.f, 0.f};
-#pragma unroll 4
-    for (int ks = 0; ks < 16; ++ks) {
-        const bf16x8 uf = *(const bf16x8*)(up + (size_t)(2 * ks) * UGP);
-#pragma unroll
-        for (int nt = 0; nt < 4; ++nt) { const bf16x8 ef = *(const bf16x8*)(ep + (size_t)(16 * nt) * 512 + 32 * ks); acc[nt] = __builtin_amdgcn_mfma_f32_16x16x32_bf16(ef, uf, acc[nt], 0, 0, 0); }
-    }
-#pragma unroll
-    for (int nt = 0; nt < 4; ++nt) *(f32x4*)(S + ((size_t)chunk * 32 + g) * 128 + 64 * nh + 16 * nt + 4 * fq) = acc[nt];
+    for (int mi = 0; mi < 4; ++mi) acc[mi] = (f32x4){0.f, 0.f, 0.f, 0.f};
+#pragma unroll
+    for (int ks = 0; ks < 16; ++ks)
+#pragma unroll
+        for (int mi = 0; mi < 4; ++mi) { const bf16x8 uf = *(const bf16x8*)(UL + (16 * mi + fr) * ULP + (2 * ks + (fq >> 1)) * 16 + 8 * (fq & 1)); acc[mi] = __builtin_amdgcn_mfma_f32_16x16x32_bf16(ef[ks], uf, acc[mi], 0, 0, 0); }
+#pragma unroll
+    for (int mi = 0; mi < 4; ++mi) *(f32x4*)(S + ((size_t)(64 * mt + 16 * mi + fr) * 32 + g) * 128 + 16 * w + 4 * fq) = acc[mi];
+    __syncthreads();
 }
 
 __device__ __forceinline__ void ssm_carry_item(int item, unsigned char* ws, const unsigned char* tab, float* L, int tid) {
@@ -588,16 +609,28 @@
 }
 
 __device__ __forceinline__ float gelu_tanh(float y) { const float z = 1.5957691216f * (y + 0.044715f * y * y * y); return y * __builtin_amdgcn_rcpf(1.0f + __builtin_amdgcn_exp2f(-1.44269504089f * z)); }
-__device__ __forceinline__ void ssm_s3_item(int item, const float* dskip, const bf16* Z, bf16* Y, unsigned char* ws, const unsigned char* tab, int tid) {
+constexpr int XLP = 136;
+constexpr int S3_XL = 64 * ULP * 2, S3_KL = S3_XL + 64 * XLP * 2;
+__device__ __forceinline__ void ssm_s3_item(int item, const float* dskip, const bf16* UH, bf16* Y, unsigned char* ws, const unsigned char* tab, unsigned char* lds, int tid) {
     const int g = item >> 3, mt = item & 7, w = tid >> 6, lane = tid & 63, fr = lane & 15, fq = lane >> 4;
     const bf16* KT = (const bf16*)(tab + TB_KT) + (size_t)g * 32 * 256; const bf16* P = (const bf16*)(tab + TB_P) + (size_t)g * 512 * 128; const bf16* XP = (const bf16*)(ws + WS_XP);
+    { u32x4 xv[2], kv2[2];
+#pragma unroll
+      for (int k = 0; k < 2; ++k) { const int i = tid + NTHR * k; xv[k] = *(const u32x4*)(XP + ((size_t)(64 * mt + (i >> 4)) * 32 + g) * 128 + (i & 15) * 8); kv2[k] = *(const u32x4*)(KT + (size_t)i * 8); }
+      ssm_stage_u(UH, g, mt, lds, tid);
+#pragma unroll
+      for (int k = 0; k < 2; ++k) { const int i = tid + NTHR * k; *(u32x4*)(lds + S3_XL + (i >> 4) * (XLP * 2) + (i & 15) * 16) = xv[k]; *(u32x4*)(lds + S3_KL + i * 16) = kv2[k]; } }
     const float* dsk = dskip + g * 16 + 4 * fq;
     const float d0 = dsk[0], d1 = dsk[1], d2 = dsk[2], d3 = dsk[3];
-    const int chunk0 = 64 * mt + fr;
+    __syncthreads();
+    const bf16* UL = (const bf16*)lds; const bf16* XL = (const bf16*)(lds + S3_XL); const bf16* KL = (const bf16*)(lds + S3_KL);
     const int shalf = fq >> 1, c20 = 8 * (fq & 1);
 #pragma unroll 1
     for (int ti = 0; ti < 4; ++ti) {
         const int t = (ti == 0) ? w : (ti == 1) ? 15 - w : (ti == 2) ? 16 + w : 31 - w;
+        bf16x8 pf[4];
+#pragma unroll
+        for (int k2 = 0; k2 < 4; ++k2) pf[k2] = *(const bf16x8*)(P + (size_t)(t * 16 + fr) * 128 + 32 * k2 + 8 * fq);
         f32x4 acc[4];
 #pragma unroll
         for (int mi = 0; mi < 4; ++mi) acc[mi] = (f32x4){0.f, 0.f, 0.f, 0.f};
@@ -606,27 +639,25 @@
         for (int ks = 0; ks < nks; ++ks) {
             const int s = 2 * ks + shalf, lag = t - s;
             bf16x8 wf = (bf16x8){0, 0, 0, 0, 0, 0, 0, 0};
-            if (lag >= 0) wf = *(const bf16x8*)(KT + (size_t)lag * 256 + fr * 16 + c20);
-#pragma unroll
-            for (int mi = 0; mi < 4; ++mi) { const bf16x8 uf = *(const bf16x8*)(Z + ((size_t)(chunk0 + 16 * mi) * TC + s) * UGP + 16 * g + c20);
+            if (lag >= 0) wf = *(const bf16x8*)(KL + lag * 256 + fr * 16 + c20);
+#pragma unroll
+            for (int mi = 0; mi < 4; ++mi) { const bf16x8 uf = *(const bf16x8*)(UL + (16 * mi + fr) * ULP + s * 16 + c20);
                 acc[mi] = __builtin_amdgcn_mfma_f32_16x16x32_bf16(wf, uf, acc[mi], 0, 0, 0); }
         }
 #pragma unroll
-        for (int k2 = 0; k2 < 4; ++k2) {
-            const bf16x8 wf = *(const bf16x8*)(P + (size_t)(t * 16 + fr) * 128 + 32 * k2 + 8 * fq);
-#pragma unroll
-            for (int mi = 0; mi < 4; ++mi) { const bf16x8 xf = *(const bf16x8*)(XP + ((size_t)(chunk0 + 16 * mi) * 32 + g) * 128 + 32 * k2 + 8 * fq);
-                acc[mi] = __builtin_amdgcn_mfma_f32_16x16x32_bf16(wf, xf, acc[mi], 0, 0, 0); }
-        }
-#pragma unroll
-        for (int mi = 0; mi < 4; ++mi) { const size_t tok = (size_t)(chunk0 + 16 * mi) * TC + t;
-            const u32x2 uu = *(const u32x2*)(Z + tok * UGP + 16 * g + 4 * fq);
+        for (int k2 = 0; k2 < 4; ++k2)
+#pragma unroll
+            for (int mi = 0; mi < 4; ++mi) { const bf16x8 xf = *(const bf16x8*)(XL + (16 * mi + fr) * XLP + 32 * k2 + 8 * fq);
+                acc[mi] = __builtin_amdgcn_mfma_f32_16x16x32_bf16(pf[k2], xf, acc[mi], 0, 0, 0); }
+#pragma unroll
+        for (int mi = 0; mi < 4; ++mi) { const size_t tok = (size_t)(64 * mt + 16 * mi + fr) * TC + t;
+            const u32x2 uu = *(const u32x2*)(UL + (16 * mi + fr) * ULP + t * 16 + 4 * fq);
             const float y0 = acc[mi][0] + d0 * bflo(uu.x), y1 = acc[mi][1] + d1 * bfhi(uu.x), y2 = acc[mi][2] + d2 * bflo(uu.y), y3 = acc[mi][3] + d3 * bfhi(uu.y);
             u32x2 o; o.x = pk2(gelu_tanh(y0), gelu_tanh(y1)); o.y = pk2(gelu_tanh(y2), gelu_tanh(y3));
             *(u32x2*)(Y + tok * AW + 16 * g + 4 * fq) = o; }
     }
-}
-
+    __syncthreads();
+}
 
 #define XB_TMO      128
 #define XB_XCNT(j)  (256  + 64 * (j))
@@ -707,7 +738,7 @@
         const int G = (int)gridDim.x + zero, bx = (int)blockIdx.x + zero;
         const int gw = bx * NWAVES + wave, ngw = G * NWAVES;
         unsigned char* ws = a.ws + zero; float* outp = a.out + zero;
-        bf16* WB = (bf16*)(ws + WS_WB); bf16* QH = (bf16*)(ws + WS_Z); bf16* UG = (bf16*)(ws + WS_Z + 144 * MiB); bf16* AK = QH + QPLANE; bf16* ACT = (bf16*)(ws + WS_ACT); bf16* Y = (bf16*)(ws + WS_Y); float* LSE = (float*)(ws + WS_LSE);
+        bf16* WB = (bf16*)(ws + WS_WB); bf16* QH = (bf16*)(ws + WS_Z); bf16* UG = (bf16*)(ws + WS_Z + 144 * MiB); bf16* UH = (bf16*)(ws + WS_Z + 208 * MiB); bf16* AK = QH + QPLANE; bf16* ACT = (bf16*)(ws + WS_ACT); bf16* Y = (bf16*)(ws + WS_Y); float* LSE = (float*)(ws + WS_LSE);
         bf16* MIX = QH;
         float* SS1 = (float*)(ws + WS_S); float* SS2 = (float*)(ws + WS_S + MiB);
         if (ph == 0) {
@@ -726,29 +757,36 @@
                 PG8_LAS float* rst = (PG8_LAS float*)(ldsl + 131088); int pbase = 0;
                 { pg8::Unit u0; if (S.next(0, u0)) { pbase = (u0.pm & ~7) * 256; for (int i = tid; i < 2048; i += NTHR) rst[i] = pg8::row_rstd(SS2, (size_t)(pbase + i)); } }
                 __syncthreads();
-                pg8::EpiZ E{QH, UG, SS2, rst, pbase};
+                pg8::EpiZ E{QH, UG, UH, SS2, rst, pbase};
                 pg8::gemm_phase<pg8::EpiZ, pg8::StaticOrder, true, true>(ldsl, tid, gm, S, E);
             } else if (k == 1) {
                 const float* gq = a.in[3 + zero] + l * 64; const float* gk = a.in[4 + zero] + l * 64;
-                u32x4 qv[2], kv[4], vv[4];
-#pragma unroll
-                for (int i = 0; i < 4; ++i) { qv[i & 1] = (u32x4){0u, 0u, 0u, 0u}; kv[i] = (u32x4){0u, 0u, 0u, 0u}; vv[i] = (u32x4){0u, 0u, 0u, 0u}; }
-                for (int arep = 0; arep < (REP_ATT ? 2 : 1); ++arep) {
-                bf16* OD = (REP_ATT && arep == 0) ? ACT : QH;
+                u32x4 qv[2], kv[4], vv[4], qv2[2], kv2[4], vv2[4];
+#pragma unroll
+                for (int i = 0; i < 4; ++i) { qv[i & 1] = (u32x4){0u, 0u, 0u, 0u}; kv[i] = (u32x4){0u, 0u, 0u, 0u}; vv[i] = (u32x4){0u, 0u, 0u, 0u}; qv2[i & 1] = (u32x4){0u, 0u, 0u, 0u}; kv2[i] = (u32x4){0u, 0u, 0u, 0u}; vv2[i] = (u32x4){0u, 0u, 0u, 0u}; }
                 if (bx < 3072) { const AttnItem A0 = attn_decode(bx); attn_load(A0, QH, tid, qv, kv, vv); }
-                for (int it = bx; it < 3072; it += G) {
-                    const AttnItem A = attn_decode(it);
-                    attn_stage(gq, gk, lds, tid, qv, kv, vv);
-                    __builtin_amdgcn_sched_barrier(0);
-                    __syncthreads();
-                    if (it + G < 3072) { const AttnItem An = attn_decode(it + G); attn_load(An, QH, tid, qv, kv, vv); }
-                    __builtin_amdgcn_sched_barrier(0);
-                    attn_compute(A, OD, LSE, lds, tid);
-                    __builtin_amdgcn_sched_barrier(0);
-                    __syncthreads();
+                if (bx + G < 3072) { const AttnItem A1 = attn_decode(bx + G); attn_load(A1, QH, tid, qv2, kv2, vv2); }
+                for (int it = bx; it < 3072; it += 2 * G) {
+                    { const AttnItem A = attn_decode(it);
+                      attn_stage(gq, gk, lds, tid, qv, kv, vv);
+                      __builtin_amdgcn_sched_barrier(0);
+                      __syncthreads();
+                      if (it + 2 * G < 3072) { const AttnItem An = attn_decode(it + 2 * G); attn_load(An, QH, tid, qv, kv, vv); }
+                      __builtin_amdgcn_sched_barrier(0);
+                      attn_compute(A, QH, LSE, lds, tid);
+                      __builtin_amdgcn_sched_barrier(0);
+                      __syncthreads(); }
+                    if (it + G < 3072) { const AttnItem A = attn_decode(it + G);
+                      attn_stage(gq, gk, lds, tid, qv2, kv2, vv2);
+                      __builtin_amdgcn_sched_barrier(0);
+                      __syncthreads();
+                      if (it + 3 * G < 3072) { const AttnItem An = attn_decode(it + 3 * G); attn_load(An, QH, tid, qv2, kv2, vv2); }
+                      __builtin_amdgcn_sched_barrier(0);
+                      attn_compute(A, QH, LSE, lds, tid);
+                      __builtin_amdgcn_sched_barrier(0);
+                      __syncthreads(); }
                 }
-                }
-                for (int it = bx; it < 256; it += G) for (int rep = 0; rep < NREP(2); ++rep) ssm_s1_item(it, UG, ws, tab, tid);
+                for (int it = bx; it < 256; it += G) for (int rep = 0; rep < NREP(2); ++rep) ssm_s1_item(it, UH, ws, tab, lds, tid);
             } else if (k == 2) {
                 if (G >= 256) {
                     if (bx < 64) { for (int rep = 0; rep < NREP(3); ++rep) ssm_carry_item(bx, ws, tab, (float*)lds, tid); }
@@ -761,13 +799,13 @@
                 }
             } else if (k == 3) {
                 const float* dskip = a.in[13 + zero] + l * 512;
-                for (int rep = 0; rep < NREP(4); ++rep) for (int it = bx; it < 256; it += G) ssm_s3_item(it, dskip, UG, Y, ws, tab, tid);
+                for (int rep = 0; rep < NREP(4); ++rep) for (int it = bx; it < 256; it += G) ssm_s3_item(it, dskip, UH, Y, ws, tab, lds, tid);
             } else if (k == 4) {
                 { pg8::Gemm gm{AK, wl + OFF_P, MTOK, DM, AW, AW}; pg8::StaticOrder S; S.init(MTOK, DM, G, bx);
-                  pg8::EpiGate1 E{MIX, DM, UG + 512, UGP};
+                  pg8::EpiGate1 E{MIX, DM, UG, UGP};
                   pg8::gemm_phase<pg8::EpiGate1, pg8::StaticOrder, true, true>(ldsl, tid, gm, S, E); }
                 { pg8::Gemm gm{Y, wl + OFF_GLU, MTOK, 2 * DM, AW, AW}; pg8::PairOrder S; S.base.init(MTOK, DM, G, bx);
-                  pg8::EpiGlu E{MIX, DM, UG + 1536, UGP};
+                  pg8::EpiGlu E{MIX, DM, UG + 1024, UGP};
                   pg8::gemm_phase<pg8::EpiGlu, pg8::PairOrder, true, true>(ldsl, tid, gm, S, E); }
             } else if (k == 5) {
                 pg8::Gemm gm{MIX, wl + OFF_OUT, MTOK, DM, DM, DM}; pg8::StaticOrder S; S.init(MTOK, DM, G, bx);
```

Result: faster. 3.557 ms (-7.0%).
